# Optimization experiments

Measured on AMD Instinct MI355X. Metric: run time of the kernel, lower is better.

## Reference

```python
"""One inference step of a hybrid causal decoder trunk (DEPTH layers) serving two request groups with shared weights.

Layer (macaron, adaLN-conditioned, pre-RMSNorm):
  x += 0.5 * gate1 * SwiGLU1(mod1(RMSNorm(x)))
  x += gate2 * TokenMix(mod2(RMSNorm(x)))
  x += 0.5 * gate3 * SwiGLU2(mod3(RMSNorm(x)))
  mod_i(h) = h * (1 + scale_i) + shift_i, with (shift, scale, gate) = adaLN(c)
TokenMix: one combined input projection -> [q,k,v (12 heads x 64) | u, v (512 each, 4 channel groups) | gate_a, gate_b (D each)]
  branch A: dilated sliding-window attention, head groups (window, dilation) = (128,1),(512,4),(2048,16), 4 heads each,
            keys at distances 0, d, 2d, ..., window (causal), group outputs weighted by their softmax denominators (LongNet).
  branch B: gMLP spatial gating, u * (W_s LN(v) + b) inside 128-position chunks, W_s lower-triangular per channel group.
  merged = sigmoid(gate_a) * (A @ W_a) + sigmoid(gate_b) * (B @ W_b); out = merged @ W_o.
Final RMSNorm. No positional encoding (NoPE).

Inputs: x_prompt (BATCH, SEQ, D_MODEL), x_sample (DEC_BATCH, DEC_SEQ, D_MODEL), c_prompt (BATCH, D_MODEL),
  c_sample (DEC_BATCH, D_MODEL), cache_kv_g{0,1,2} (DEPTH, DEC_BATCH, min(W_g, PAST_LEN), 2, 4, 64): last K/V rows of
  each dilated head group (row i = position PAST_LEN - L_g + i, [:, :, 0]=K, [:, :, 1]=V), then the weights.
Output tuple:
  (y_prompt (BATCH, SEQ, D_MODEL),
   y_sample (DEC_BATCH, DEC_SEQ, D_MODEL),
   kv_g0_prompt (DEPTH, BATCH, min(128, SEQ), 2, 4, 64),
   kv_g1_prompt (DEPTH, BATCH, min(512, SEQ), 2, 4, 64),
   kv_g2_prompt (DEPTH, BATCH, min(2048, SEQ), 2, 4, 64),
   vrows_prompt (DEPTH, BATCH, CHUNK, D_GMLP)      -- normalised v rows of the current (last) chunk,
   kv_g0_sample (DEPTH, DEC_BATCH, min(128, PAST_LEN + DEC_SEQ), 2, 4, 64),
   kv_g1_sample (DEPTH, DEC_BATCH, min(512, PAST_LEN + DEC_SEQ), 2, 4, 64),
   kv_g2_sample (DEPTH, DEC_BATCH, min(2048, PAST_LEN + DEC_SEQ), 2, 4, 64),
   vrows_sample (DEPTH, DEC_BATCH, DEC_SEQ, D_GMLP)  -- v rows of the new chunk started at PAST_LEN)
"""
import jax, jax.numpy as jnp
from jax import lax

D_MODEL = 1024
BATCH = 16
SEQ = 4096
DEPTH = 1
DEC_BATCH = 128
DEC_SEQ = 1
PAST_LEN = 8192

HEAD_DIM = 64
HEADS_PER_GROUP = 4
DIL_GROUPS = ((128, 1), (512, 4), (2048, 16))
N_HEADS_A = HEADS_PER_GROUP * len(DIL_GROUPS)
D_ATTN = N_HEADS_A * HEAD_DIM
D_GMLP = 512
GMLP_GROUPS = 4
GMLP_GROUP_DIM = D_GMLP // GMLP_GROUPS
CHUNK = 128
D_FF = 2816
N_ADA = 9
EPS = 1e-6
IN_SPLITS = (D_ATTN, 2 * D_ATTN, 3 * D_ATTN, 3 * D_ATTN + D_GMLP, 3 * D_ATTN + 2 * D_GMLP,
             3 * D_ATTN + 2 * D_GMLP + D_MODEL)
D_IN = 3 * D_ATTN + 2 * D_GMLP + 2 * D_MODEL


def rms_norm(x, g):
    xf = x.astype(jnp.float32)
    r = lax.rsqrt(jnp.mean(xf * xf, axis=-1, keepdims=True) + EPS)
    return (xf * r).astype(x.dtype) * g


def layer_norm(x, g, b):
    xf = x.astype(jnp.float32)
    mu = jnp.mean(xf, axis=-1, keepdims=True)
    var = jnp.mean(jnp.square(xf - mu), axis=-1, keepdims=True)
    return ((xf - mu) * lax.rsqrt(var + EPS)).astype(x.dtype) * g + b


def swiglu(h, w_up, w_down):
    a, b = jnp.split(h @ w_up, 2, axis=-1)
    return (jax.nn.silu(a) * b) @ w_down


def dilated_attn_prompt(q, k, v, window, dil):
    """Causal dilated window attention over a full sequence.
    q, k, v: (B, S, H, dh). Query t reads keys t - n*dil, n = 0..window//dil.
    Positions are split by residue mod dil; on each strided subsequence the pattern is a
    129-key band, evaluated in 128-row blocks against (previous block, own block).
    Returns out (B, S, H, dh) and log-sum-exp (B, S, H) in float32."""
    B, S, H, dh = q.shape
    nk = window // dil
    span = nk * dil
    s_pad = -(-S // span) * span
    nb = s_pad // span

    def to_blocks(t):
        t = jnp.pad(t, ((0, 0), (0, s_pad - S), (0, 0), (0, 0)))
        return t.reshape(B, nb, nk, dil, H, dh).transpose(0, 3, 4, 1, 2, 5)

    def with_prev(t):
        prev = jnp.pad(t, ((0, 0), (0, 0), (0, 0), (1, 0), (0, 0), (0, 0)))[:, :, :, :-1]
        return jnp.concatenate([prev, t], axis=4)

    qb = to_blocks(q)
    k2 = with_prev(to_blocks(k))
    v2 = with_prev(to_blocks(v))
    s = jnp.einsum("brhnid,brhnjd->brhnij", qb, k2,
                   preferred_element_type=jnp.float32) * (dh ** -0.5)
    i = jnp.arange(nk)[:, None]
    j = jnp.arange(2 * nk)[None, :]
    band = (j >= i) & (j <= i + nk)
    not_before_start = (jnp.arange(nb) > 0)[:, None, None] | (j >= nk)[None]
    mask = band[None] & not_before_start
    s = jnp.where(mask, s, -jnp.inf)
    lse = jax.nn.logsumexp(s, axis=-1)
    p = jnp.exp(s - lse[..., None]).astype(v.dtype)
    o = jnp.einsum("brhnij,brhnjd->brhnid", p, v2)
    o = o.transpose(0, 3, 4, 1, 2, 5).reshape(B, s_pad, H, dh)[:, :S]
    lse = lse.transpose(0, 3, 4, 1, 2).reshape(B, s_pad, H)[:, :S]
    return o, lse


def dilated_attn_sample(q, k_all, v_all, window, dil):
    """q: (Bd, T, H, dh) for the T newest positions; k_all, v_all: (Bd, L + T, H, dh) = window buffer + new rows.
    Keys gathered by stride at local index (L + t) - n*dil, n = 0..window//dil."""
    Bd, T, H, dh = q.shape
    L = k_all.shape[1] - T
    nk = window // dil
    idx = (L + jnp.arange(T))[:, None] - dil * jnp.arange(nk + 1)[None, :]
    valid = idx >= 0
    idx = jnp.maximum(idx, 0)
    kg = k_all[:, idx]
    vg = v_all[:, idx]
    s = jnp.einsum("bthd,btkhd->bthk", q, kg,
                   preferred_element_type=jnp.float32) * (dh ** -0.5)
    s = jnp.where(valid[None, :, None, :], s, -jnp.inf)
    lse = jax.nn.logsumexp(s, axis=-1)
    p = jnp.exp(s - lse[..., None]).astype(v_all.dtype)
    o = jnp.einsum("bthk,btkhd->bthd", p, vg)
    return o, lse


def token_mix(h, caches, w_in, w_ba, w_bb, w_o, v_ln_g, v_ln_b, w_s, b_s):
    B, T, _ = h.shape
    proj = h @ w_in
    q, k, v, u, vb, ga, gb = jnp.split(proj, IN_SPLITS, axis=-1)
    shp = (B, T, N_HEADS_A, HEAD_DIM)
    q, k, v = q.reshape(shp), k.reshape(shp), v.reshape(shp)

    outs, lses, kv_states = [], [], []
    for g, (win, dil) in enumerate(DIL_GROUPS):
        sl = slice(g * HEADS_PER_GROUP, (g + 1) * HEADS_PER_GROUP)
        kv_new = jnp.stack([k[:, :, sl], v[:, :, sl]], axis=2)
        if caches is None:
            kv_all = kv_new
            o, lse = dilated_attn_prompt(q[:, :, sl], k[:, :, sl], v[:, :, sl], win, dil)
        else:
            kv_all = jnp.concatenate([caches[g], kv_new], axis=1)
            o, lse = dilated_attn_sample(q[:, :, sl], kv_all[:, :, 0], kv_all[:, :, 1], win, dil)
        kv_states.append(kv_all[:, kv_all.shape[1] - min(win, kv_all.shape[1]):])
        outs.append(o)
        lses.append(lse)
    wts = jax.nn.softmax(jnp.stack(lses, axis=0), axis=0)
    attn = (jnp.stack(outs, axis=0) * wts[..., None].astype(h.dtype))
    attn = attn.transpose(1, 2, 0, 3, 4).reshape(B, T, D_ATTN)

    vn = layer_norm(vb, v_ln_g, v_ln_b)
    ws = w_s * jnp.tril(jnp.ones((CHUNK, CHUNK), w_s.dtype))
    if caches is None:
        vc = vn.reshape(B, T // CHUNK, CHUNK, GMLP_GROUPS, GMLP_GROUP_DIM)
        mixed = jnp.einsum("gij,bcjgd->bcigd", ws, vc) + b_s.T[None, None, :, :, None]
        v_state = vn[:, T - CHUNK:]
    else:
        vc = vn.reshape(B, T, GMLP_GROUPS, GMLP_GROUP_DIM)
        mixed = jnp.einsum("gij,bjgd->bigd", ws[:, :T, :T], vc) + b_s[:, :T].T[None, :, :, None]
        v_state = vn
    gm = u * mixed.reshape(B, T, D_GMLP)

    merged = jax.nn.sigmoid(ga) * (attn @ w_ba) + jax.nn.sigmoid(gb) * (gm @ w_bb)
    return merged @ w_o, (kv_states[0], kv_states[1], kv_states[2], v_state)


def decoder_layer(x, c, caches, ada_w, ada_b, norm_g, ffn1_up, ffn1_down, w_in, w_ba, w_bb, w_o,
                  v_ln_g, v_ln_b, w_s, b_s, ffn2_up, ffn2_down):
    B = c.shape[0]
    mod = (jax.nn.silu(c) @ ada_w + ada_b).reshape(B, N_ADA, D_MODEL)[:, None]

    def pre(i, t):
        return rms_norm(t, norm_g[i]) * (1 + mod[:, :, 3 * i + 1]) + mod[:, :, 3 * i]

    x = x + 0.5 * mod[:, :, 2] * swiglu(pre(0, x), ffn1_up, ffn1_down)
    y, states = token_mix(pre(1, x), caches, w_in, w_ba, w_bb, w_o, v_ln_g, v_ln_b, w_s, b_s)
    x = x + mod[:, :, 5] * y
    x = x + 0.5 * mod[:, :, 8] * swiglu(pre(2, x), ffn2_up, ffn2_down)
    return x, states


def setup_inputs(seed: int = 0) -> dict:
    key = jax.random.key(seed)
    ks = jax.random.split(key, 24)
    f32 = jnp.float32

    def nrm(k, shape, scale):
        return jax.random.normal(k, shape, f32) * scale

    lens = [min(w, PAST_LEN) for w, _ in DIL_GROUPS]
    return {
        "x_prompt": nrm(ks[0], (BATCH, SEQ, D_MODEL), 1.0),
        "x_sample": nrm(ks[1], (DEC_BATCH, DEC_SEQ, D_MODEL), 1.0),
        "c_prompt": nrm(ks[2], (BATCH, D_MODEL), 1.0),
        "c_sample": nrm(ks[3], (DEC_BATCH, D_MODEL), 1.0),
        "cache_kv_g0": nrm(ks[4], (DEPTH, DEC_BATCH, lens[0], 2, HEADS_PER_GROUP, HEAD_DIM), 1.0),
        "cache_kv_g1": nrm(ks[5], (DEPTH, DEC_BATCH, lens[1], 2, HEADS_PER_GROUP, HEAD_DIM), 1.0),
        "cache_kv_g2": nrm(ks[6], (DEPTH, DEC_BATCH, lens[2], 2, HEADS_PER_GROUP, HEAD_DIM), 1.0),
        "ada_w": nrm(ks[7], (DEPTH, D_MODEL, N_ADA * D_MODEL), 0.5 * D_MODEL ** -0.5),
        "ada_b": nrm(ks[8], (DEPTH, N_ADA * D_MODEL), 0.02),
        "norm_g": 1.0 + nrm(ks[9], (DEPTH, 3, D_MODEL), 0.02),
        "ffn1_up": nrm(ks[10], (DEPTH, D_MODEL, 2 * D_FF), D_MODEL ** -0.5),
        "ffn1_down": nrm(ks[11], (DEPTH, D_FF, D_MODEL), D_FF ** -0.5),
        "w_in": nrm(ks[12], (DEPTH, D_MODEL, D_IN), D_MODEL ** -0.5),
        "w_branch_a": nrm(ks[13], (DEPTH, D_ATTN, D_MODEL), D_ATTN ** -0.5),
        "w_branch_b": nrm(ks[14], (DEPTH, D_GMLP, D_MODEL), D_GMLP ** -0.5),
        "w_out": nrm(ks[15], (DEPTH, D_MODEL, D_MODEL), D_MODEL ** -0.5),
        "v_ln_g": 1.0 + nrm(ks[16], (DEPTH, D_GMLP), 0.02),
        "v_ln_b": nrm(ks[17], (DEPTH, D_GMLP), 0.02),
        "w_spatial": nrm(ks[18], (DEPTH, GMLP_GROUPS, CHUNK, CHUNK), CHUNK ** -0.5),
        "b_spatial": 1.0 + nrm(ks[19], (DEPTH, GMLP_GROUPS, CHUNK), 0.02),
        "ffn2_up": nrm(ks[20], (DEPTH, D_MODEL, 2 * D_FF), D_MODEL ** -0.5),
        "ffn2_down": nrm(ks[21], (DEPTH, D_FF, D_MODEL), D_FF ** -0.5),
        "final_g": 1.0 + nrm(ks[22], (D_MODEL,), 0.02),
    }


def reference(x_prompt, x_sample, c_prompt, c_sample, cache_kv_g0, cache_kv_g1, cache_kv_g2,
              ada_w, ada_b, norm_g, ffn1_up, ffn1_down, w_in, w_branch_a, w_branch_b, w_out,
              v_ln_g, v_ln_b, w_spatial, b_spatial, ffn2_up, ffn2_down, final_g):
    hp, hs = x_prompt, x_sample
    st_p, st_s = [], []
    for l in range(DEPTH):
        weights = (ada_w[l], ada_b[l], norm_g[l], ffn1_up[l], ffn1_down[l], w_in[l], w_branch_a[l],
                   w_branch_b[l], w_out[l], v_ln_g[l], v_ln_b[l], w_spatial[l], b_spatial[l],
                   ffn2_up[l], ffn2_down[l])
        hp, sp = decoder_layer(hp, c_prompt, None, *weights)
        hs, ss = decoder_layer(hs, c_sample, (cache_kv_g0[l], cache_kv_g1[l], cache_kv_g2[l]), *weights)
        st_p.append(sp)
        st_s.append(ss)
    y_prompt = rms_norm(hp, final_g)
    y_sample = rms_norm(hs, final_g)
    kv_g0_prompt = jnp.stack([s[0] for s in st_p])
    kv_g1_prompt = jnp.stack([s[1] for s in st_p])
    kv_g2_prompt = jnp.stack([s[2] for s in st_p])
    vrows_prompt = jnp.stack([s[3] for s in st_p])
    kv_g0_sample = jnp.stack([s[0] for s in st_s])
    kv_g1_sample = jnp.stack([s[1] for s in st_s])
    kv_g2_sample = jnp.stack([s[2] for s in st_s])
    vrows_sample = jnp.stack([s[3] for s in st_s])
    return (y_prompt, y_sample, kv_g0_prompt, kv_g1_prompt, kv_g2_prompt, vrows_prompt,
            kv_g0_sample, kv_g1_sample, kv_g2_sample, vrows_sample)
```

## Files before the change

### kernel.hip

```cpp
#include <hip/hip_runtime.h>
#include <cstdio>
#include <cstdint>

#define LAS __attribute__((address_space(3)))
#define GAS __attribute__((address_space(1)))
typedef unsigned short bf16_t;
typedef short bf16x8 __attribute__((ext_vector_type(8)));
typedef short s16x4 __attribute__((ext_vector_type(4)));
typedef float f32x4 __attribute__((ext_vector_type(4)));
typedef float f32x2 __attribute__((ext_vector_type(2)));
typedef float f32x16 __attribute__((ext_vector_type(16)));
typedef unsigned u32x4 __attribute__((ext_vector_type(4)));
typedef unsigned u32x2 __attribute__((ext_vector_type(2)));
typedef GAS unsigned gu32;

#ifndef SIMPLE_GEMM
#define SIMPLE_GEMM 0
#endif

constexpr int D = 1024, NB = 16, SEQ = 4096, MP = NB * SEQ  , DB = 128  , MPAD = MP + 256;
constexpr int FF = 2816, DIN = 5376, DATT = 768, DG = 512, KAG = DATT + DG  , NADA = 9 * D;
constexpr int NMOD = NB + DB;
constexpr float EPS = 1e-6f;
constexpr size_t O_YP = 0, O_YS = 67108864, O_KV0P = 67239936, O_KV1P = 68288512, O_KV2P = 72482816, O_VRP = 89260032,
                 O_KV0S = 90308608, O_KV1S = 98697216, O_KV2S = 132251648, O_VRS = 266469376, O_END = 266534912;

__device__ __forceinline__ unsigned cvt_pk_bf16(float lo, float hi) { unsigned r; asm volatile("v_cvt_pk_bf16_f32 %0, %1, %2" : "=v"(r) : "v"(lo), "v"(hi)); return r; }
__device__ __forceinline__ float bf2f(unsigned short b) { return __uint_as_float((unsigned)b << 16); }
__device__ __forceinline__ float bflo(unsigned w) { return __uint_as_float(w << 16); }
__device__ __forceinline__ float bfhi(unsigned w) { return __uint_as_float(w & 0xffff0000u); }
__device__ __forceinline__ float fast_rcp(float x) { return __builtin_amdgcn_rcpf(x); }
__device__ __forceinline__ float sigmoidf_(float x) { return fast_rcp(1.0f + __builtin_amdgcn_exp2f(-1.44269504089f * x)); }
__device__ __forceinline__ float siluf_(float x) { return x * sigmoidf_(x); }

namespace pg8 {
#define PG8_LAS __attribute__((address_space(3)))
constexpr int BM = 256, BK = 64, HALF = 128, HTB = HALF * BK * 2  , STAGE_BYTES = 8 * HTB, NXCD = 8, WGM = 8;

__host__ __device__ __forceinline__ int lds_byte(int r, int c) { const int st = (r >> 4) * 2 + (c >> 5), rr = r & 15, cc = c & 31, ob = rr * 64 + cc * 2; return st * 1024 + (ob ^ (((ob >> 9) & 1) << 5)); }
__host__ __device__ __forceinline__ void stage_rc(int b, int& R, int& C) { const int st = b / 1024, sb = b % 1024, swz = sb ^ (((sb >> 9) & 1) << 5); R = (st >> 1) * 16 + swz / 64; C = (st & 1) * 32 + (swz % 64) / 2; }
__host__ __device__ __forceinline__ int perm32(int rho) { const int n = rho >> 4, i = rho & 15; return 8 * (i >> 2) + 4 * n + (i & 3); }

struct Unit { int pm, pn; };
struct Gemm { const bf16_t* A; const bf16_t* Bt; int M, N, K; };

struct StaticOrder {
    int nM, nN, nwg, G, c;
    __host__ __device__ void init(int M, int N, int G_, int c_) { nM = M / BM; nN = N / BM; nwg = nM * nN; G = G_; c = c_; }
    __host__ __device__ bool next(int i, Unit& u) const {
        const long L = (long)i * G + c; if (L >= nwg) return false;
        int wgid = (int)L; { const int q = nwg / NXCD, r = nwg % NXCD, xcd = wgid % NXCD, off = wgid / NXCD; wgid = (xcd < r ? xcd * (q + 1) : r * (q + 1) + (xcd - r) * q) + off; }
        const int nig = WGM * nN, gid = wgid / nig, fm = gid * WGM, gsz = (nM - fm) < WGM ? (nM - fm) : WGM;
        u.pm = fm + ((wgid % nig) % gsz); u.pn = (wgid % nig) / gsz; return true;
    }
    __device__ __forceinline__ void a_ready(const Unit&) const {}
    __device__ __forceinline__ void done(const Unit&) const {}
};


struct EpiUp {
    static constexpr bool PERM = true, AFTER_DRAIN = false; static constexpr int MID_T = 0;
    bf16_t* H;
    __device__ __forceinline__ void operator()(const f32x4 (&acc)[2][2][4][2], const Unit& u, int wr, int wc, int fr, int fq) const {
        const int row0 = u.pm * BM + wr * 64 + fr, col0 = u.pn * HALF + wc * 32 + 8 * fq;
#pragma unroll
        for (int ai = 0; ai < 2; ++ai)
#pragma unroll
            for (int m = 0; m < 4; ++m) {
                const f32x4 a0 = acc[ai][0][m][0], a1 = acc[ai][0][m][1], b0 = acc[ai][1][m][0], b1 = acc[ai][1][m][1];
                u32x4 w;
                w.x = cvt_pk_bf16(siluf_(a0[0]) * b0[0], siluf_(a0[1]) * b0[1]); w.y = cvt_pk_bf16(siluf_(a0[2]) * b0[2], siluf_(a0[3]) * b0[3]);
                w.z = cvt_pk_bf16(siluf_(a1[0]) * b1[0], siluf_(a1[1]) * b1[1]); w.w = cvt_pk_bf16(siluf_(a1[2]) * b1[2], siluf_(a1[3]) * b1[3]);
                *(u32x4*)(H + (size_t)(row0 + ai * HALF + m * 16) * FF + col0) = w;
            }
    }
};
struct EpiResid {
    static constexpr bool PERM = false, AFTER_DRAIN = false; static constexpr int MID_T = 0;
    const float* base; float* out; const float* mod; int gate_idx; float gs;
    __device__ __forceinline__ void operator()(const f32x4 (&acc)[2][2][4][2], const Unit& u, int wr, int wc, int fr, int fq) const {
        const int row0 = u.pm * BM + wr * 64 + fr, col0 = u.pn * BM + wc * 32 + 4 * fq;
        const float* gp = mod + (size_t)(u.pm >> 4) * NADA + gate_idx * D + col0;
        f32x4 gv[2][2];
#pragma unroll
        for (int bj = 0; bj < 2; ++bj)
#pragma unroll
            for (int n = 0; n < 2; ++n) gv[bj][n] = *(const f32x4*)(gp + bj * HALF + n * 16) * gs;
#pragma unroll
        for (int ai = 0; ai < 2; ++ai)
#pragma unroll
            for (int m = 0; m < 4; ++m) { const size_t off = (size_t)(row0 + ai * HALF + m * 16) * D + col0;
#pragma unroll
                for (int bj = 0; bj < 2; ++bj)
#pragma unroll
                    for (int n = 0; n < 2; ++n) { const f32x4 bs = *(const f32x4*)(base + off + bj * HALF + n * 16); *(f32x4*)(out + off + bj * HALF + n * 16) = bs + gv[bj][n] * acc[ai][bj][m][n]; } }
    }
};
struct EpiProj {
    static constexpr bool PERM = true, AFTER_DRAIN = false; static constexpr int MID_T = 0;
    bf16_t *QKV, *U, *VB, *SA, *SB; float* out;
    __device__ __forceinline__ void operator()(const f32x4 (&acc)[2][2][4][2], const Unit& u, int wr, int wc, int fr, int fq) const {
        const int pn = u.pn, row0 = u.pm * BM + wr * 64 + fr, c8 = wc * 32 + 8 * fq;
        bf16_t* dst; int ld; bool sig = false;
        if (pn < 9) { dst = QKV + pn * BM; ld = 3 * DATT; }
        else if (pn < 11) { dst = U + (pn - 9) * BM; ld = DG; }
        else if (pn < 13) { dst = VB + (pn - 11) * BM; ld = DG; }
        else if (pn < 17) { dst = SA + (pn - 13) * BM; ld = D; sig = true; }
        else { dst = SB + (pn - 17) * BM; ld = D; sig = true; }
#pragma unroll
        for (int ai = 0; ai < 2; ++ai)
#pragma unroll
            for (int m = 0; m < 4; ++m) { bf16_t* rowp = dst + (size_t)(row0 + ai * HALF + m * 16) * ld + c8;
#pragma unroll
                for (int bj = 0; bj < 2; ++bj) { f32x4 v0 = acc[ai][bj][m][0], v1 = acc[ai][bj][m][1];
                    if (sig) {
#pragma unroll
                        for (int e = 0; e < 4; ++e) { v0[e] = sigmoidf_(v0[e]); v1[e] = sigmoidf_(v1[e]); } }
                    u32x4 w; w.x = cvt_pk_bf16(v0[0], v0[1]); w.y = cvt_pk_bf16(v0[2], v0[3]); w.z = cvt_pk_bf16(v1[0], v1[1]); w.w = cvt_pk_bf16(v1[2], v1[3]);
                    *(u32x4*)(rowp + bj * HALF) = w; } }
        if (pn >= 3 && pn < 9) {
            const int g = (pn - 3) % 3, isv = (pn >= 6) ? 1 : 0, win = 128 << (2 * g), b = u.pm >> 4, t0 = (u.pm & 15) * BM;
            if (t0 + BM > SEQ - win) {
                const size_t obase = (g == 0 ? O_KV0P : (g == 1 ? O_KV1P : O_KV2P)) + (size_t)b * win * 512 + isv * 256 + c8;
#pragma unroll
                for (int ai = 0; ai < 2; ++ai)
#pragma unroll
                    for (int m = 0; m < 4; ++m) { const int i = t0 + ai * HALF + wr * 64 + m * 16 + fr - (SEQ - win);
                        if (i >= 0) { float* p = out + obase + (size_t)i * 512;
#pragma unroll
                            for (int bj = 0; bj < 2; ++bj) { *(f32x4*)(p + bj * HALF) = acc[ai][bj][m][0]; *(f32x4*)(p + bj * HALF + 4) = acc[ai][bj][m][1]; } } }
            }
        }
    }
};
struct EpiMerge {
    static constexpr bool PERM = true, AFTER_DRAIN = false; static constexpr int MID_T = DATT / 64;
    const bf16_t *SA, *SB; bf16_t* MG;
    __device__ __forceinline__ void mid(f32x4 (&acc)[2][2][4][2], const Unit& u, int wr, int wc, int fr, int fq) const {
        int row0 = u.pm * BM + wr * 64 + fr; const int col0 = u.pn * BM + wc * 32 + 8 * fq;
        asm volatile("" : "+v"(row0));
#pragma unroll
        for (int ai = 0; ai < 2; ++ai)
#pragma unroll
            for (int m = 0; m < 4; ++m) { const size_t off = (size_t)(row0 + ai * HALF + m * 16) * D + col0;
#pragma unroll
                for (int bj = 0; bj < 2; ++bj) { const u32x4 a = *(const u32x4*)(SA + off + bj * HALF), b = *(const u32x4*)(SB + off + bj * HALF);
                    f32x4 r0, r1;
                    r0[0] = bflo(a.x) * fast_rcp(bflo(b.x)); r0[1] = bfhi(a.x) * fast_rcp(bfhi(b.x)); r0[2] = bflo(a.y) * fast_rcp(bflo(b.y)); r0[3] = bfhi(a.y) * fast_rcp(bfhi(b.y));
                    r1[0] = bflo(a.z) * fast_rcp(bflo(b.z)); r1[1] = bfhi(a.z) * fast_rcp(bfhi(b.z)); r1[2] = bflo(a.w) * fast_rcp(bflo(b.w)); r1[3] = bfhi(a.w) * fast_rcp(bfhi(b.w));
                    acc[ai][bj][m][0] *= r0; acc[ai][bj][m][1] *= r1; } }
    }
    __device__ __forceinline__ void operator()(const f32x4 (&acc)[2][2][4][2], const Unit& u, int wr, int wc, int fr, int fq) const {
        const int row0 = u.pm * BM + wr * 64 + fr, col0 = u.pn * BM + wc * 32 + 8 * fq;
#pragma unroll
        for (int ai = 0; ai < 2; ++ai)
#pragma unroll
            for (int m = 0; m < 4; ++m) { const size_t off = (size_t)(row0 + ai * HALF + m * 16) * D + col0;
#pragma unroll
                for (int bj = 0; bj < 2; ++bj) { const u32x4 b = *(const u32x4*)(SB + off + bj * HALF); const f32x4 v0 = acc[ai][bj][m][0], v1 = acc[ai][bj][m][1];
                    u32x4 w; w.x = cvt_pk_bf16(v0[0] * bflo(b.x), v0[1] * bfhi(b.x)); w.y = cvt_pk_bf16(v0[2] * bflo(b.y), v0[3] * bfhi(b.y));
                    w.z = cvt_pk_bf16(v1[0] * bflo(b.z), v1[1] * bfhi(b.z)); w.w = cvt_pk_bf16(v1[2] * bflo(b.w), v1[3] * bfhi(b.w));
                    *(u32x4*)(MG + off + bj * HALF) = w; } }
    }
};

template <class Epi, class Sched>
__device__ __forceinline__ void gemm_simple(const Gemm g, const Sched& S, const Epi& E) {
    const int tid = threadIdx.x, wid = __builtin_amdgcn_readfirstlane(tid >> 6), lane = tid & 63, wr = wid >> 2, wc = wid & 3, fr = lane & 15, fq = lane >> 4;
    const int K = g.K; Unit cur;
    for (int ui = 0; S.next(ui, cur); ++ui) {
        f32x4 acc[2][2][4][2];
#pragma unroll
        for (int a = 0; a < 2; ++a)
#pragma unroll
            for (int b = 0; b < 2; ++b)
#pragma unroll
                for (int m = 0; m < 4; ++m)
#pragma unroll
                    for (int n = 0; n < 2; ++n) acc[a][b][m][n] = (f32x4){0.f, 0.f, 0.f, 0.f};
        const bf16_t* ap = g.A + (size_t)(cur.pm * BM + wr * 64 + fr) * K + 8 * fq;
        const bf16_t* bp[2];
#pragma unroll
        for (int n = 0; n < 2; ++n) bp[n] = g.Bt + (size_t)(cur.pn * BM + wc * 32 + (Epi::PERM ? perm32(16 * n + fr) : 16 * n + fr)) * K + 8 * fq;
        for (int t = 0; t < K / 32; ++t) {
            if constexpr (Epi::MID_T > 0) { if (t == 2 * Epi::MID_T) E.mid(acc, cur, wr, wc, fr, fq); }
            bf16x8 Af[2][4], Bf[2][2];
#pragma unroll
            for (int ai = 0; ai < 2; ++ai)
#pragma unroll
                for (int m = 0; m < 4; ++m) Af[ai][m] = *(const bf16x8*)(ap + (size_t)(ai * HALF + m * 16) * K + t * 32);
#pragma unroll
            for (int bj = 0; bj < 2; ++bj)
#pragma unroll
                for (int n = 0; n < 2; ++n) Bf[bj][n] = *(const bf16x8*)(bp[n] + (size_t)(bj * HALF) * K + t * 32);
#pragma unroll
            for (int ai = 0; ai < 2; ++ai)
#pragma unroll
                for (int bj = 0; bj < 2; ++bj)
#pragma unroll
                    for (int m = 0; m < 4; ++m)
#pragma unroll
                        for (int n = 0; n < 2; ++n) acc[ai][bj][m][n] = __builtin_amdgcn_mfma_f32_16x16x32_bf16(Bf[bj][n], Af[ai][m], acc[ai][bj][m][n], 0, 0, 0);
        }
        E(acc, cur, wr, wc, fr, fq);
    }
}

template <class Epi, class Sched, bool ALIGN_EPI = false, bool SP2 = false>
__device__ __forceinline__ void gemm_phase(PG8_LAS unsigned char* lds, const Gemm g, const Sched& S, const Epi& E) {
    const int tid = threadIdx.x, wid = __builtin_amdgcn_readfirstlane(tid >> 6), lane = tid & 63, wr = wid >> 2, wc = wid & 3, fr = lane & 15, fq = lane >> 4;
    const int K = g.K, nt = K / BK;
    unsigned voffA[2], voffB[2];
#pragma unroll
    for (int i = 0; i < 2; ++i) { int R, C; stage_rc(tid * 16 + i * 8192, R, C); const int Rb = Epi::PERM ? ((R & ~31) + perm32(R & 31)) : R;
        voffA[i] = (unsigned)(R * K + C) * 2u; voffB[i] = (unsigned)(Rb * K + C) * 2u; }
    const size_t kstep = (size_t)(BK * 2);
    const size_t hstep = (size_t)HALF * K * 2;
    const size_t tstep = 2 * hstep;
    const unsigned ldsw = (unsigned)wid * 1024u;
    const int aoff = lds_byte(wr * 64 + fr, fq * 8), boff = lds_byte(wc * 32 + fr, fq * 8);
#define PG8_SA(b, h) (((b) * 2 + (h)) * HTB)
#define PG8_SB(b, h) ((4 + (b) * 2 + (h)) * HTB)
#define PG8_STAGE(bufoff, gbase, voff) do { _Pragma("unroll") for (int _i = 0; _i < 2; ++_i) \
        __builtin_amdgcn_global_load_lds((const unsigned*)((const char*)(gbase) + (voff)[_i]), (PG8_LAS unsigned*)(lds + (bufoff) + ldsw + _i * 8192), 16, 0, 0); } while (0)
#define PG8_LDA(dst, b, h) do { _Pragma("unroll") for (int m = 0; m < 4; ++m) _Pragma("unroll") for (int k = 0; k < 2; ++k) dst[m][k] = *(const PG8_LAS bf16x8*)(lds + PG8_SA(b, h) + aoff + m * 2048 + k * 1024); } while (0)
#define PG8_LDB(dst, b, h) do { _Pragma("unroll") for (int n = 0; n < 2; ++n) _Pragma("unroll") for (int k = 0; k < 2; ++k) dst[n][k] = *(const PG8_LAS bf16x8*)(lds + PG8_SB(b, h) + boff + n * 2048 + k * 1024); } while (0)
#define PG8_MMA(ai, bj, At, Bt) do { __builtin_amdgcn_s_setprio(1); _Pragma("unroll") for (int m = 0; m < 4; ++m) _Pragma("unroll") for (int n = 0; n < 2; ++n) _Pragma("unroll") for (int k = 0; k < 2; ++k) \
        acc[ai][bj][m][n] = __builtin_amdgcn_mfma_f32_16x16x32_bf16(Bt[n][k], At[m][k], acc[ai][bj][m][n], 0, 0, 0); __builtin_amdgcn_s_setprio(0); } while (0)
#define PG8_WAIT_V(n) asm volatile("s_waitcnt vmcnt(" #n ")" ::: "memory")
#define PG8_WAIT_L(n) asm volatile("s_waitcnt lgkmcnt(" #n ")" ::: "memory")
#define PG8_BAR __builtin_amdgcn_s_barrier()
#define PG8_SCHED __builtin_amdgcn_sched_barrier(0)
    Unit cur, nxt; int ui = 0;
    if (!S.next(0, cur)) return;
    f32x4 acc[2][2][4][2];
#pragma unroll
    for (int a = 0; a < 2; ++a)
#pragma unroll
        for (int b = 0; b < 2; ++b)
#pragma unroll
            for (int m = 0; m < 4; ++m)
#pragma unroll
                for (int n = 0; n < 2; ++n) acc[a][b][m][n] = (f32x4){0.f, 0.f, 0.f, 0.f};
    bf16x8 At[4][2], B0[2][2], B1[2][2];
    const char* cA = (const char*)g.A + (size_t)cur.pm * tstep; const char* cB = (const char*)g.Bt + (size_t)cur.pn * tstep;
    S.a_ready(cur);
    if constexpr (SP2) {
        PG8_STAGE(PG8_SB(0, 0), cB, voffB); PG8_STAGE(PG8_SB(0, 1), cB + hstep, voffB); PG8_STAGE(PG8_SA(0, 0), cA, voffA); PG8_STAGE(PG8_SA(0, 1), cA + hstep, voffA);
        if (wr == 1) PG8_BAR;
        PG8_WAIT_V(2); PG8_BAR;
        PG8_STAGE(PG8_SB(1, 0), cB + kstep, voffB); PG8_STAGE(PG8_SA(1, 0), cA + kstep, voffA); PG8_STAGE(PG8_SB(1, 1), cB + hstep + kstep, voffB);
        PG8_WAIT_V(6); PG8_BAR;
    } else {
        PG8_STAGE(PG8_SB(0, 0), cB, voffB); PG8_STAGE(PG8_SA(0, 0), cA, voffA); PG8_STAGE(PG8_SB(0, 1), cB + hstep, voffB); PG8_STAGE(PG8_SA(0, 1), cA + hstep, voffA);
        if (wr == 1) PG8_BAR;
        PG8_WAIT_V(4); PG8_BAR;
        PG8_STAGE(PG8_SB(1, 0), cB + kstep, voffB); PG8_STAGE(PG8_SA(1, 0), cA + kstep, voffA); PG8_STAGE(PG8_SB(1, 1), cB + hstep + kstep, voffB);
        PG8_WAIT_V(6); PG8_BAR;
    }
    for (;;) {
        const bool has_next = S.next(ui + 1, nxt);
        const char* nA = has_next ? (const char*)g.A + (size_t)nxt.pm * tstep : cA; const char* nB = has_next ? (const char*)g.Bt + (size_t)nxt.pn * tstep : cB;
        for (int t = 0; t < nt; t += 2) {
            const bool last = (t == nt - 2);
            if constexpr (Epi::MID_T > 0) { if (t == Epi::MID_T) E.mid(acc, cur, wr, wc, fr, fq); }
            const char* a1 = cA + (size_t)(t + 1) * kstep;
            const char* a2 = last ? nA : cA + (size_t)(t + 2) * kstep; const char* b2 = last ? nB : cB + (size_t)(t + 2) * kstep;
            const char* a3 = a2 + kstep; const char* b3 = b2 + kstep;
            if (last && has_next) S.a_ready(nxt);
            if constexpr (SP2) {
            PG8_LDB(B0, 0, 0); PG8_LDB(B1, 0, 1); PG8_SCHED; PG8_LDA(At, 0, 0); PG8_STAGE(PG8_SA(1, 1), a1 + hstep, voffA);
            PG8_WAIT_V(8); PG8_WAIT_L(0); PG8_BAR; PG8_MMA(0, 0, At, B0); PG8_MMA(0, 1, At, B1); PG8_BAR; PG8_SCHED;
            PG8_LDA(At, 0, 1); PG8_STAGE(PG8_SB(0, 0), b2, voffB); PG8_STAGE(PG8_SB(0, 1), b2 + hstep, voffB); PG8_STAGE(PG8_SA(0, 0), a2, voffA);
            PG8_WAIT_V(8); PG8_WAIT_L(0); PG8_BAR; PG8_MMA(1, 0, At, B0); PG8_MMA(1, 1, At, B1); PG8_BAR; PG8_SCHED;
            PG8_LDB(B0, 1, 0); PG8_LDB(B1, 1, 1); PG8_SCHED; PG8_LDA(At, 1, 0); PG8_STAGE(PG8_SA(0, 1), a2 + hstep, voffA);
            PG8_WAIT_V(8); PG8_WAIT_L(0); PG8_BAR; PG8_MMA(0, 0, At, B0); PG8_MMA(0, 1, At, B1); PG8_BAR; PG8_SCHED;
            PG8_LDA(At, 1, 1); PG8_STAGE(PG8_SB(1, 0), b3, voffB); PG8_STAGE(PG8_SB(1, 1), b3 + hstep, voffB); PG8_STAGE(PG8_SA(1, 0), a3, voffA);
            PG8_WAIT_V(8); PG8_WAIT_L(0); PG8_BAR; PG8_MMA(1, 0, At, B0); PG8_MMA(1, 1, At, B1); PG8_BAR; PG8_SCHED;
            } else {
            PG8_LDB(B0, 0, 0); PG8_SCHED; PG8_LDA(At, 0, 0); PG8_STAGE(PG8_SA(1, 1), a1 + hstep, voffA);
            PG8_WAIT_L(8); PG8_BAR; PG8_WAIT_L(0); PG8_MMA(0, 0, At, B0); PG8_BAR; PG8_SCHED;
            PG8_LDB(B1, 0, 1); PG8_STAGE(PG8_SB(0, 0), b2, voffB);
            PG8_BAR; PG8_WAIT_L(0); PG8_MMA(0, 1, At, B1); PG8_BAR;
            PG8_LDA(At, 0, 1); PG8_STAGE(PG8_SA(0, 0), a2, voffA);
            PG8_BAR; PG8_WAIT_L(0); PG8_MMA(1, 0, At, B0); PG8_BAR; PG8_SCHED;
            PG8_STAGE(PG8_SB(0, 1), b2 + hstep, voffB);
            PG8_WAIT_V(6); PG8_BAR; PG8_MMA(1, 1, At, B1); PG8_BAR;
            PG8_LDB(B0, 1, 0); PG8_SCHED; PG8_LDA(At, 1, 0); PG8_STAGE(PG8_SA(0, 1), a2 + hstep, voffA);
            PG8_WAIT_L(8); PG8_BAR; PG8_WAIT_L(0); PG8_MMA(0, 0, At, B0); PG8_BAR; PG8_SCHED;
            PG8_LDB(B1, 1, 1); PG8_STAGE(PG8_SB(1, 0), b3, voffB);
            PG8_BAR; PG8_WAIT_L(0); PG8_MMA(0, 1, At, B1); PG8_BAR;
            PG8_LDA(At, 1, 1); PG8_STAGE(PG8_SA(1, 0), a3, voffA);
            PG8_BAR; PG8_WAIT_L(0); PG8_MMA(1, 0, At, B0); PG8_BAR; PG8_SCHED;
            PG8_STAGE(PG8_SB(1, 1), b3 + hstep, voffB);
            PG8_WAIT_V(6); PG8_BAR; PG8_MMA(1, 1, At, B1); PG8_BAR;
            }
        }
        if constexpr (ALIGN_EPI) { if (wr == 0) PG8_BAR; }
        if constexpr (!Epi::AFTER_DRAIN) { E(acc, cur, wr, wc, fr, fq); S.done(cur); }
        if (!has_next) break;
#pragma unroll
        for (int a = 0; a < 2; ++a)
#pragma unroll
            for (int b = 0; b < 2; ++b)
#pragma unroll
                for (int m = 0; m < 4; ++m)
#pragma unroll
                    for (int n = 0; n < 2; ++n) acc[a][b][m][n] = (f32x4){0.f, 0.f, 0.f, 0.f};
        cur = nxt; cA = nA; cB = nB; ++ui;
        if constexpr (ALIGN_EPI) { if (wr == 1) PG8_BAR; }
    }
    PG8_WAIT_V(0);
    if constexpr (!ALIGN_EPI) { if (wr == 0) PG8_BAR; }
    PG8_BAR;
    if constexpr (Epi::AFTER_DRAIN) { E.fused(acc, cur, wr, wc, fr, fq, lds, wid, lane); S.done(cur); }
#undef PG8_SA
#undef PG8_SB
#undef PG8_STAGE
#undef PG8_LDA
#undef PG8_LDB
#undef PG8_MMA
#undef PG8_WAIT_V
#undef PG8_WAIT_L
#undef PG8_BAR
#undef PG8_SCHED
}
}

constexpr int NWAVES = 8;
constexpr int NPH = 15;
#ifndef MK_SEGS
#define MK_SEGS {0, NPH}
#endif
constexpr int SEGS[] = MK_SEGS;
constexpr int N_LAUNCHES = (int)(sizeof(SEGS) / sizeof(int)) / 2;
static_assert(N_LAUNCHES >= 1 && N_LAUNCHES <= 16, "1..16 launch segments");

constexpr size_t MiB = 1u << 20;
constexpr size_t WS_CTL = 0, CTL_ZERO_BYTES = 1 * MiB;
constexpr size_t WS_W1U = 2 * MiB, WS_W1D = 13 * MiB, WS_WIN = 19 * MiB, WS_WAB = 30 * MiB, WS_WO = 33 * MiB, WS_W2U = 35 * MiB, WS_W2D = 46 * MiB, WS_ADAW = 52 * MiB;
constexpr size_t WS_AADA = 70 * MiB;
constexpr size_t WS_MOD = 71 * MiB;
constexpr size_t WS_WSP = 77 * MiB;
constexpr size_t WS_XS = 78 * MiB;
constexpr size_t WS_PROJS = 79 * MiB;
constexpr size_t WS_LSE = 82 * MiB;
constexpr size_t WS_XN = 96 * MiB;
constexpr size_t WS_H = 226 * MiB;
constexpr size_t WS_QKV = 226 * MiB;
constexpr size_t WS_U = 514 * MiB;
constexpr size_t WS_VB = 580 * MiB;
constexpr size_t WS_SA = 644 * MiB, WS_SB = 772 * MiB;
constexpr size_t WS_AG = 900 * MiB;
constexpr size_t WS_MG = 1062 * MiB;
constexpr size_t WS_END = 1192 * MiB;
static_assert(WS_W1U + (size_t)2 * FF * D * 2 <= WS_W1D && WS_W1D + (size_t)D * FF * 2 <= WS_WIN && WS_WIN + (size_t)DIN * D * 2 <= WS_WAB && WS_WAB + (size_t)D * KAG * 2 <= WS_WO && WS_WO + (size_t)D * D * 2 <= WS_W2U, "ws map 1");
static_assert(WS_W2U + (size_t)2 * FF * D * 2 <= WS_W2D && WS_W2D + (size_t)D * FF * 2 <= WS_ADAW && WS_ADAW + (size_t)NADA * D * 2 <= WS_AADA && WS_MOD + (size_t)NMOD * NADA * 4 <= WS_WSP, "ws map 2");
static_assert(WS_PROJS + (size_t)DB * DIN * 4 <= WS_LSE && WS_LSE + (size_t)MP * 12 * 4 <= WS_XN && WS_XN + (size_t)MPAD * D * 2 <= WS_H && WS_H + (size_t)MPAD * FF * 2 <= WS_VB, "ws map 3");
static_assert(WS_QKV + (size_t)MP * 2304 * 2 <= WS_U && WS_U + (size_t)MP * DG * 2 <= WS_VB && WS_VB + (size_t)MP * DG * 2 <= WS_SA && WS_SA + (size_t)MP * D * 2 <= WS_SB && WS_SB + (size_t)MP * D * 2 <= WS_AG, "ws map 4");
static_assert(WS_AG + (size_t)MPAD * KAG * 2 <= WS_MG && WS_MG + (size_t)MPAD * D * 2 <= WS_END, "ws map 5");
constexpr int CW_BAR = 4096;

constexpr int RING_OFF = 0, RING_BYTES = 131072;
constexpr int LDSCTL_OFF = RING_BYTES, MISC_OFF = LDSCTL_OFF + 320;
constexpr int SMP_OFF = RING_BYTES + 1024;
constexpr int LDS_BYTES = 147456;
static_assert(MISC_OFF + 128 <= SMP_OFF && SMP_OFF + 10240 <= LDS_BYTES, "LDS map");

#define RLX_AGENT __ATOMIC_RELAXED, __HIP_MEMORY_SCOPE_AGENT
#define LDS_WAIT() asm volatile("s_waitcnt lgkmcnt(0)" ::: "memory")
#define VM_WAIT() asm volatile("s_waitcnt vmcnt(0)" ::: "memory")

#define XB_TMO      128
#define XB_XCNT(j)  (256  + 64 * (j))
#define XB_XSUB(j)  (1280 + 64 * (j))
#define XB_XGEN(j)  (2304 + 64 * (j))
#define XB_TOP      3328
#define XB_TOPGEN   3392
#define XCD_BAR_WORDS 3456
#define XB_SPIN_CAP (1u << 18)

__device__ __forceinline__ unsigned xb_ld(unsigned* p)              { return __hip_atomic_load(p, __ATOMIC_RELAXED, __HIP_MEMORY_SCOPE_AGENT); }
__device__ __forceinline__ unsigned xb_add(unsigned* p, unsigned v) { return __hip_atomic_fetch_add(p, v, __ATOMIC_RELAXED, __HIP_MEMORY_SCOPE_AGENT); }
__device__ __forceinline__ unsigned xb_xcc_id() { return (unsigned)__builtin_amdgcn_s_getreg((3 << 11) | 20) & 0xFu; }
#define XB_SPIN(cond, bar) do { unsigned _sp = 0; while (cond) { __builtin_amdgcn_s_sleep(1); \
    if ((++_sp & 255u) == 0u) { if (xb_ld(&(bar)[XB_TMO])) break; if (_sp > XB_SPIN_CAP) { atomicAdd(&(bar)[XB_TMO], 1u); break; } } } } while (0)

struct XcdBarrier {
    unsigned* bar; unsigned x;
    volatile LAS unsigned* st;
};

__device__ __forceinline__ XcdBarrier xcd_barrier_post(unsigned* bar, volatile LAS unsigned* st) {
    XcdBarrier b; b.bar = bar; b.x = xb_xcc_id(); b.st = st;
    if (threadIdx.x == 0) (void)xb_add(&bar[XB_XCNT(b.x)], 1u);
    return b;
}
__device__ __forceinline__ void xcd_barrier_complete(unsigned* bar, unsigned x, unsigned& nloc, unsigned& nx) {
    const unsigned G = gridDim.x * gridDim.y * gridDim.z;
    unsigned sum, cnt, mine, sp = 0u;
    for (;;) {
        sum = 0u; cnt = 0u; mine = 0u;
#pragma unroll
        for (unsigned j = 0; j < 16; ++j) { const unsigned c = xb_ld(&bar[XB_XCNT(j)]); sum += c; cnt += (c > 0u) ? 1u : 0u; mine = (j == x) ? c : mine; }
        if (sum == G) break;
        __builtin_amdgcn_s_sleep(1);
        if ((++sp & 255u) == 0u) { if (xb_ld(&bar[XB_TMO])) break; if (sp > XB_SPIN_CAP) { atomicAdd(&bar[XB_TMO], 1u); break; } }
    }
    nloc = mine > 0u ? mine : 1u; nx = cnt > 0u ? cnt : 1u;
}

__device__ __forceinline__ void xcd_barrier(const XcdBarrier& b) {
    asm volatile("s_waitcnt vmcnt(0)" ::: "memory");
    __syncthreads();
    if (threadIdx.x == 0) {
        unsigned* bar = b.bar;
        __builtin_amdgcn_s_waitcnt(0);
        unsigned nloc = b.st[0], nx = b.st[1];
        if (nloc == 0u) { xcd_barrier_complete(bar, b.x, nloc, nx); b.st[0] = nloc; b.st[1] = nx; }
        const unsigned old = xb_add(&bar[XB_XSUB(b.x)], 1u);
        const unsigned gen = old / nloc;
        if (old + 1u == (gen + 1u) * nloc) {
            __builtin_amdgcn_fence(__ATOMIC_RELEASE, "agent");
            asm volatile("s_waitcnt vmcnt(0)" ::: "memory");
            const unsigned og = xb_add(&bar[XB_TOP], 1u);
            const unsigned tg = og / nx;
            if (og + 1u == (tg + 1u) * nx) xb_add(&bar[XB_TOPGEN], 1u);
            else XB_SPIN(xb_ld(&bar[XB_TOPGEN]) == tg, bar);
            __builtin_amdgcn_fence(__ATOMIC_ACQUIRE, "agent");
            xb_add(&bar[XB_XGEN(b.x)], 1u);
            asm volatile("s_waitcnt vmcnt(0)" ::: "memory");
        } else {
            XB_SPIN(xb_ld(&bar[XB_XGEN(b.x)]) == gen, bar);
            __builtin_amdgcn_fence(__ATOMIC_ACQUIRE, "agent");
            asm volatile("s_waitcnt vmcnt(0)" ::: "memory");
        }
    }
    __syncthreads();
}

__device__ __forceinline__ float wave_sum(float v) {
#pragma unroll
    for (int o = 1; o < 64; o <<= 1) v += __shfl_xor(v, o);
    return v;
}
__device__ __forceinline__ float wave_max(float v) {
#pragma unroll
    for (int o = 1; o < 64; o <<= 1) v = fmaxf(v, __shfl_xor(v, o));
    return v;
}
__device__ __forceinline__ unsigned offb(unsigned row, unsigned ch) { return 256u * row + 16u * (ch ^ (((row & 3u) << 2) | ((row >> 2) & 3u))); }
typedef short v4i16_t __attribute__((ext_vector_type(4)));
__device__ __forceinline__ s16x4 tr_read(LAS unsigned char* p) { return __builtin_bit_cast(s16x4, __builtin_amdgcn_ds_read_tr16_b64_v4i16((LAS v4i16_t*)p)); }
__device__ __forceinline__ int crow(int reg, int h) { return (reg & 3) + 8 * (reg >> 2) + 4 * h; }
#define MFMA32(a, b, c) __builtin_amdgcn_mfma_f32_32x32x16_bf16((a), (b), (c), 0, 0, 0)
#define MFMA16(a, b, c) __builtin_amdgcn_mfma_f32_16x16x32_bf16((a), (b), (c), 0, 0, 0)

struct Args { const float* in[23]; float* out; unsigned char* ws; int ph_lo, ph_hi, li, pad; };

__device__ __forceinline__ void p0_transpose_item(const float* W, int K, int N, bf16_t* WT, int ldt, int koff, int mode, LAS float* scr, int item, int lane) {
    const int nblk = N / 32, kb = item / nblk, nb = item % nblk, k0 = 64 * kb, n0 = 32 * nb;
#pragma unroll 8
    for (int i = 0; i < 32; ++i) { const int kk = 2 * i + (lane >> 5); scr[kk * 33 + (lane & 31)] = W[(size_t)(k0 + kk) * N + n0 + (lane & 31)]; }
    LDS_WAIT(); asm volatile("" ::: "memory");
    int rbase = n0;
    if (mode == 1) { const int j = n0 >= FF ? n0 - FF : n0; rbase = 256 * (j >> 7) + (j & 127) + (n0 >= FF ? 128 : 0); }
    const int c = lane & 7;
#pragma unroll
    for (int j = 0; j < 4; ++j) { const int n = (lane >> 3) + 8 * j; const LAS float* s = scr + (8 * c) * 33 + n;
        u32x4 o; o.x = cvt_pk_bf16(s[0 * 33], s[1 * 33]); o.y = cvt_pk_bf16(s[2 * 33], s[3 * 33]); o.z = cvt_pk_bf16(s[4 * 33], s[5 * 33]); o.w = cvt_pk_bf16(s[6 * 33], s[7 * 33]);
        *(u32x4*)(WT + (size_t)(rbase + n) * ldt + koff + k0 + 8 * c) = o; }
    LDS_WAIT(); asm volatile("" ::: "memory");
}
__device__ __forceinline__ void kv_copy(const float* cache, float* outp, int L, size_t gt, size_t NT) {
    const size_t n4 = (size_t)DB * L * 128;
    const f32x4* src = (const f32x4*)cache + 128; f32x4* dst = (f32x4*)outp;
    for (size_t i = gt; i < n4; i += 4 * NT) {
        f32x4 v[4]; bool ok[4];
#pragma unroll
        for (int j = 0; j < 4; ++j) { const size_t k = i + j * NT; ok[j] = k < n4 && (int)((k >> 7) % (size_t)L) != L - 1; if (ok[j]) v[j] = __builtin_nontemporal_load(src + k); }
#pragma unroll
        for (int j = 0; j < 4; ++j) { const size_t k = i + j * NT; if (ok[j]) __builtin_nontemporal_store(v[j], dst + k); }
    }
}

template <int NBF>
__device__ __forceinline__ void skinny_dot(f32x4 (&acc)[NBF], const bf16_t* ap, const bf16_t* bp0, const bf16_t* bp1, int nsteps) {
    for (int s = 0; s < nsteps; s += 8) {
        bf16x8 a[8], b0[8], b1[8];
#pragma unroll
        for (int j = 0; j < 8; ++j) { a[j] = *(const bf16x8*)(ap + (s + j) * 32); b0[j] = *(const bf16x8*)(bp0 + (s + j) * 32); if (NBF > 1) b1[j] = *(const bf16x8*)(bp1 + (s + j) * 32); }
#pragma unroll
        for (int j = 0; j < 8; ++j) { acc[0] = MFMA16(b0[j], a[j], acc[0]); if (NBF > 1) acc[1] = MFMA16(b1[j], a[j], acc[1]); }
    }
}

__device__ __forceinline__ void norm_mod_rows(const float* X, const float* XSmp, const float* gain, const float* mod, int idx, bf16_t* XN, int gw, int NGW, int lane) {
    for (int blk = gw; blk < MP / 32 + DB; blk += NGW) {
        const bool smp = blk >= MP / 32;
        const int b = smp ? NB + (blk - MP / 32) : (blk >> 7);
        const float* mp = mod + (size_t)b * NADA + (3 * idx) * D;
        f32x4 ca[4], cs[4];
#pragma unroll
        for (int j = 0; j < 4; ++j) { const int col = 4 * lane + 256 * j; const f32x4 gg = *(const f32x4*)(gain + col), sc = *(const f32x4*)(mp + D + col); ca[j] = gg * (sc + 1.0f); cs[j] = *(const f32x4*)(mp + col); }
        const int nrows = smp ? 1 : 32;
        const float* src = smp ? XSmp + (size_t)(blk - MP / 32) * D : X + (size_t)blk * 32 * D;
        bf16_t* dst = XN + (smp ? (size_t)(MP + blk - MP / 32) : (size_t)blk * 32) * D;
        for (int rr = 0; rr < nrows; ++rr) {
            f32x4 v[4]; float ss = 0.f;
#pragma unroll
            for (int j = 0; j < 4; ++j) { v[j] = *(const f32x4*)(src + (size_t)rr * D + 4 * lane + 256 * j); ss += (v[j][0] * v[j][0] + v[j][1] * v[j][1]) + (v[j][2] * v[j][2] + v[j][3] * v[j][3]); }
            const float r = __builtin_amdgcn_rsqf(wave_sum(ss) * (1.0f / D) + EPS);
#pragma unroll
            for (int j = 0; j < 4; ++j) { const f32x4 o = v[j] * r * ca[j] + cs[j]; u32x2 w; w.x = cvt_pk_bf16(o[0], o[1]); w.y = cvt_pk_bf16(o[2], o[3]); *(u32x2*)(dst + (size_t)rr * D + 4 * lane + 256 * j) = w; }
        }
    }
}
__device__ __forceinline__ void final_norm_rows(float* Y, const float* XSmp, float* YS, const float* gain, int gw, int NGW, int lane) {
    f32x4 cg[4];
#pragma unroll
    for (int j = 0; j < 4; ++j) cg[j] = *(const f32x4*)(gain + 4 * lane + 256 * j);
    for (int blk = gw; blk < MP / 32 + DB; blk += NGW) {
        const bool smp = blk >= MP / 32;
        const int nrows = smp ? 1 : 32;
        const float* src = smp ? XSmp + (size_t)(blk - MP / 32) * D : Y + (size_t)blk * 32 * D;
        float* dst = smp ? YS + (size_t)(blk - MP / 32) * D : Y + (size_t)blk * 32 * D;
        for (int rr = 0; rr < nrows; ++rr) {
            f32x4 v[4]; float ss = 0.f;
#pragma unroll
            for (int j = 0; j < 4; ++j) { v[j] = *(const f32x4*)(src + (size_t)rr * D + 4 * lane + 256 * j); ss += (v[j][0] * v[j][0] + v[j][1] * v[j][1]) + (v[j][2] * v[j][2] + v[j][3] * v[j][3]); }
            const float r = __builtin_amdgcn_rsqf(wave_sum(ss) * (1.0f / D) + EPS);
#pragma unroll
            for (int j = 0; j < 4; ++j) *(f32x4*)(dst + (size_t)rr * D + 4 * lane + 256 * j) = v[j] * r * cg[j];
        }
    }
}

struct AttnUnit { int hp, g, b, dsh, r, n, head0; size_t tok0; };
__device__ __forceinline__ AttnUnit attn_decode(int unit) {
    AttnUnit a; a.hp = unit & 1; const int rn = (unit >> 1) & 31, gb = unit >> 6; a.g = gb % 3; a.b = gb / 3;
    a.dsh = 2 * a.g; const int dil = 1 << a.dsh; a.r = rn & (dil - 1); a.n = rn >> a.dsh; a.tok0 = (size_t)a.b * SEQ + a.r; a.head0 = 4 * a.g + 2 * a.hp; return a;
}
__device__ __forceinline__ void attn_load(const bf16_t* QKV, int unit, int tid, u32x4 (&kreg)[8], u32x4 (&vreg)[8]) {
    const AttnUnit a = attn_decode(unit);
    const int jj_lo = (a.n == 0) ? 128 : 0;
#pragma unroll
    for (int it = 0; it < 8; ++it) {
        const int cid = it * 512 + tid, row = cid >> 4, ch = cid & 15;
        if (row >= jj_lo) {
            const size_t tok = a.tok0 + ((size_t)((a.n - 1) * 128 + row) << a.dsh);
            const bf16_t* src = QKV + tok * 2304 + a.head0 * 64 + ch * 8;
            kreg[it] = *(const u32x4*)(src + DATT); vreg[it] = *(const u32x4*)(src + 2 * DATT);
        }
    }
}
__device__ __forceinline__ void attn_load_q(const bf16_t* QKV, int unit, int wave, int lane, bf16x8 (&qf)[4]) {
    const AttnUnit a = attn_decode(unit);
    const int hsel = wave >> 2, qsub = wave & 3, ql = lane & 31, h = lane >> 5;
    const size_t tokq = a.tok0 + ((size_t)(a.n * 128 + 32 * qsub + ql) << a.dsh);
    const bf16_t* qp = QKV + tokq * 2304 + (a.head0 + hsel) * 64 + 8 * h;
#pragma unroll
    for (int dc = 0; dc < 4; ++dc) qf[dc] = *(const bf16x8*)(qp + 16 * dc);
}
__device__ __forceinline__ void attn_write(LAS unsigned char* lds, int unit, int tid, const u32x4 (&kreg)[8], const u32x4 (&vreg)[8]) {
    const AttnUnit a = attn_decode(unit);
    const int jj_lo = (a.n == 0) ? 128 : 0;
    LAS unsigned char* Kimg = lds; LAS unsigned char* Vimg = lds + 65536;
#pragma unroll
    for (int it = 0; it < 8; ++it) {
        const int cid = it * 512 + tid, row = cid >> 4, ch = cid & 15;
        if (row >= jj_lo) { *(LAS u32x4*)(Kimg + offb(row, ch)) = kreg[it]; *(LAS u32x4*)(Vimg + offb(row, ch)) = vreg[it]; }
    }
}
__device__ __forceinline__ void attn_compute(LAS unsigned char* lds, bf16_t* AG, float* LSE, int unit, int wave, int lane, const bf16x8 (&qf)[4]) {
    const AttnUnit a = attn_decode(unit);
    const int n = a.n;
    LAS unsigned char* Kimg = lds; LAS unsigned char* Vimg = lds + 65536;
    const int hsel = wave >> 2, qsub = wave & 3, ql = lane & 31, h = lane >> 5;
    const int q4 = (lane & 15) >> 2, p4 = lane & 3, blk = (lane >> 4) & 1;
    const size_t tokq = a.tok0 + ((size_t)(n * 128 + 32 * qsub + ql) << a.dsh);
    const float cs = 0.125f * 1.44269504089f;
    f32x16 o0, o1;
#pragma unroll
    for (int i = 0; i < 16; ++i) { o0[i] = 0.f; o1[i] = 0.f; }
    float m = -INFINITY, l = 0.f;
#pragma unroll
    for (int tt = 0; tt < 5; ++tt) {
        const int jt = qsub + tt;
        if (!(n == 0 && jt < 4)) {
            f32x16 s;
#pragma unroll
            for (int i = 0; i < 16; ++i) s[i] = 0.f;
#pragma unroll
            for (int dc = 0; dc < 4; ++dc) { const bf16x8 kf = *(const LAS bf16x8*)(Kimg + offb(32 * jt + ql, hsel * 8 + 2 * dc + h)); s = MFMA32(kf, qf[dc], s); }
            float tm = -INFINITY;
#pragma unroll
            for (int i = 0; i < 16; ++i) { const int kr = crow(i, h); bool ok = true; if (tt == 0) ok = (kr >= ql); if (tt == 4) ok = (kr <= ql); s[i] = ok ? s[i] : -INFINITY; tm = fmaxf(tm, s[i]); }
            tm = fmaxf(tm, __shfl_xor(tm, 32));
            const float mn = fmaxf(m, tm), alpha = __builtin_amdgcn_exp2f((m - mn) * cs), mc = mn * cs;
            m = mn;
            float ps = 0.f;
#pragma unroll
            for (int i = 0; i < 16; ++i) { const float p = __builtin_amdgcn_exp2f(s[i] * cs - mc); s[i] = p; ps += p; }
            l = l * alpha + ps;
#pragma unroll
            for (int i = 0; i < 16; ++i) { o0[i] *= alpha; o1[i] *= alpha; }
#pragma unroll
            for (int ks = 0; ks < 2; ++ks) {
                u32x4 pw;
                pw.x = cvt_pk_bf16(s[8 * ks + 0], s[8 * ks + 1]); pw.y = cvt_pk_bf16(s[8 * ks + 2], s[8 * ks + 3]);
                pw.z = cvt_pk_bf16(s[8 * ks + 4], s[8 * ks + 5]); pw.w = cvt_pk_bf16(s[8 * ks + 6], s[8 * ks + 7]);
                const bf16x8 pf = __builtin_bit_cast(bf16x8, pw);
                const int row0 = 32 * jt + 16 * ks + 4 * h + q4;
#pragma unroll
                for (int c = 0; c < 2; ++c) {
                    const int chv = hsel * 8 + 4 * c + 2 * blk + (p4 >> 1);
                    const s16x4 lo = tr_read(Vimg + offb(row0, chv) + 8 * (p4 & 1)), hi = tr_read(Vimg + offb(row0 + 8, chv) + 8 * (p4 & 1));
                    const bf16x8 vf = __builtin_shufflevector(lo, hi, 0, 1, 2, 3, 4, 5, 6, 7);
                    if (c == 0) o0 = MFMA32(vf, pf, o0); else o1 = MFMA32(vf, pf, o1);
                }
            }
        }
    }
    l += __shfl_xor(l, 32);
    const float inv = 1.0f / l;
    bf16_t* op = AG + tokq * KAG + (a.head0 + hsel) * 64 + 4 * h;
#pragma unroll
    for (int gq = 0; gq < 4; ++gq) {
        u32x2 w0, w1;
        w0.x = cvt_pk_bf16(o0[4 * gq] * inv, o0[4 * gq + 1] * inv); w0.y = cvt_pk_bf16(o0[4 * gq + 2] * inv, o0[4 * gq + 3] * inv);
        w1.x = cvt_pk_bf16(o1[4 * gq] * inv, o1[4 * gq + 1] * inv); w1.y = cvt_pk_bf16(o1[4 * gq + 2] * inv, o1[4 * gq + 3] * inv);
        *(u32x2*)(op + 8 * gq) = w0; *(u32x2*)(op + 32 + 8 * gq) = w1;
    }
    if (h == 0) LSE[tokq * 12 + a.head0 + hsel] = m * 0.125f + __logf(l);
}
__device__ __forceinline__ void attn_prompt_phase(LAS unsigned char* lds, const bf16_t* QKV, bf16_t* AG, float* LSE, int vcu, int G, int tid, int wave, int lane) {
    constexpr int NU = NB * 3 * 32 * 2;
    u32x4 kreg[8], vreg[8]; bf16x8 qn[4], qc[4];
    int u = vcu;
    if (u < NU) { attn_load(QKV, u, tid, kreg, vreg); attn_load_q(QKV, u, wave, lane, qn); }
    while (u < NU) {
        attn_write(lds, u, tid, kreg, vreg);
#pragma unroll
        for (int dc = 0; dc < 4; ++dc) qc[dc] = qn[dc];
        __syncthreads();
        const int un = u + G;
        if (un < NU) { attn_load(QKV, un, tid, kreg, vreg); attn_load_q(QKV, un, wave, lane, qn); }
        attn_compute(lds, AG, LSE, u, wave, lane, qc);
        __syncthreads();
        u = un;
    }
}

__device__ __forceinline__ void gmlp_phase(LAS unsigned char* lds, const bf16_t* VB, const bf16_t* U, const bf16_t* WSP, const float* bsp, const float* lng, const float* lnb, bf16_t* AG, float* out,
                                           int vcu, int G, int wave, int lane) {
    const int grp = wave >> 1, ql = lane & 31, h = lane >> 5, q4 = (lane & 15) >> 2, p4 = lane & 3, blk = (lane >> 4) & 1;
    bf16x8 bw[20];
    {
        const bf16_t* wg = WSP + (size_t)grp * 128 * 128 + 8 * h;
        int idx = 0;
#pragma unroll
        for (int s = 0; s < 8; ++s)
#pragma unroll
            for (int it = s >> 1; it < 4; ++it) { bw[idx] = *(const bf16x8*)(wg + (size_t)(32 * it + ql) * 128 + 16 * s); ++idx; }
    }
    const f32x4 g0 = *(const f32x4*)(lng + 8 * lane), g1 = *(const f32x4*)(lng + 8 * lane + 4), b0 = *(const f32x4*)(lnb + 8 * lane), b1 = *(const f32x4*)(lnb + 8 * lane + 4);
    for (int unit = vcu; unit < NB * 32; unit += G) {
        const int b = unit >> 5, c = unit & 31;
        const size_t tokb = (size_t)b * SEQ + c * 128;
        {
            LAS unsigned char* img = lds + (lane >> 4) * 32768;
            u32x4 xr[16];
#pragma unroll
            for (int jr = 0; jr < 16; ++jr) xr[jr] = *(const u32x4*)(VB + (tokb + 16 * wave + jr) * DG + 8 * lane);
#pragma unroll
            for (int jr = 0; jr < 16; ++jr) {
                const int j = 16 * wave + jr; const u32x4 x = xr[jr];
                f32x4 v0, v1; v0[0] = bflo(x.x); v0[1] = bfhi(x.x); v0[2] = bflo(x.y); v0[3] = bfhi(x.y); v1[0] = bflo(x.z); v1[1] = bfhi(x.z); v1[2] = bflo(x.w); v1[3] = bfhi(x.w);
                const float mean = wave_sum((v0[0] + v0[1]) + (v0[2] + v0[3]) + (v1[0] + v1[1]) + (v1[2] + v1[3])) * (1.0f / DG);
                v0 = v0 - mean; v1 = v1 - mean;
                const float var = wave_sum((v0[0] * v0[0] + v0[1] * v0[1]) + (v0[2] * v0[2] + v0[3] * v0[3]) + (v1[0] * v1[0] + v1[1] * v1[1]) + (v1[2] * v1[2] + v1[3] * v1[3])) * (1.0f / DG);
                const float rstd = __builtin_amdgcn_rsqf(var + EPS);
                v0 = v0 * rstd * g0 + b0; v1 = v1 * rstd * g1 + b1;
                if (c == 31) { float* vo = out + O_VRP + ((size_t)b * 128 + j) * DG + 8 * lane; *(f32x4*)vo = v0; *(f32x4*)(vo + 4) = v1; }
                u32x4 w; w.x = cvt_pk_bf16(v0[0], v0[1]); w.y = cvt_pk_bf16(v0[2], v0[3]); w.z = cvt_pk_bf16(v1[0], v1[1]); w.w = cvt_pk_bf16(v1[2], v1[3]);
                *(LAS u32x4*)(img + offb(j, lane & 15)) = w;
            }
        }
        __syncthreads();
        LAS unsigned char* img = lds + grp * 32768;
#pragma unroll 1
        for (int cc = 0; cc < 2; ++cc) {
            const int c32 = (wave & 1) * 2 + cc;
            f32x16 acc[4];
#pragma unroll
            for (int it = 0; it < 4; ++it)
#pragma unroll
                for (int i = 0; i < 16; ++i) acc[it][i] = 0.f;
            const int chv = 4 * c32 + 2 * blk + (p4 >> 1);
            int idx = 0;
#pragma unroll
            for (int s = 0; s < 8; ++s) {
                const int row0 = 16 * s + 8 * h + q4;
                const s16x4 lo = tr_read(img + offb(row0, chv) + 8 * (p4 & 1)), hi = tr_read(img + offb(row0 + 4, chv) + 8 * (p4 & 1));
                const bf16x8 af = __builtin_shufflevector(lo, hi, 0, 1, 2, 3, 4, 5, 6, 7);
#pragma unroll
                for (int it = s >> 1; it < 4; ++it) { acc[it] = MFMA32(af, bw[idx], acc[it]); ++idx; }
            }
#pragma unroll
            for (int it = 0; it < 4; ++it) {
                const int i = 32 * it + ql; const float bias = bsp[grp * 128 + i];
                const size_t tok = tokb + i;
                const bf16_t* up = U + tok * DG + grp * 128 + 32 * c32 + 4 * h;
                bf16_t* gp = AG + tok * KAG + DATT + grp * 128 + 32 * c32 + 4 * h;
#pragma unroll
                for (int gq = 0; gq < 4; ++gq) { const u32x2 uu = *(const u32x2*)(up + 8 * gq);
                    u32x2 w; w.x = cvt_pk_bf16(bflo(uu.x) * (acc[it][4 * gq] + bias), bfhi(uu.x) * (acc[it][4 * gq + 1] + bias)); w.y = cvt_pk_bf16(bflo(uu.y) * (acc[it][4 * gq + 2] + bias), bfhi(uu.y) * (acc[it][4 * gq + 3] + bias));
                    *(u32x2*)(gp + 8 * gq) = w; }
            }
        }
        __syncthreads();
    }
}

__device__ __forceinline__ void sample_unit(LAS unsigned char* lds, const float* PROJS, const float* c0, const float* c1, const float* c2, const float* wsp, const float* bsp, const float* lng, const float* lnb,
                                            bf16_t* AG, float* out, int b, int tid, int wave, int lane) {
    LAS float* qs = (LAS float*)(lds + SMP_OFF) + wave * 64;
    LAS float* ps = (LAS float*)(lds + SMP_OFF + 2048) + wave * 128;
    LAS float* osh = (LAS float*)(lds + SMP_OFF + 6144);
    LAS float* lsv = (LAS float*)(lds + SMP_OFF + 9216);
    const float* pr = PROJS + (size_t)b * DIN;
#pragma unroll 1
    for (int head = wave; head < 12; head += 8) {
        const int g = head >> 2, hh = head & 3, dsh = 2 * g, L = 128 << dsh;
        const float* cg = (g == 0 ? c0 : (g == 1 ? c1 : c2)) + (size_t)b * L * 512;
        const float qv = pr[head * 64 + lane];
        qs[lane] = qv;
        LDS_WAIT(); asm volatile("" ::: "memory");
        float sc[2];
#pragma unroll
        for (int kk = 0; kk < 2; ++kk) {
            const float* kp = cg + ((size_t)(lane + 64 * kk) << dsh) * 512 + hh * 64;
            float d = 0.f;
#pragma unroll
            for (int j = 0; j < 16; ++j) { const f32x4 kv = *(const f32x4*)(kp + 4 * j); const f32x4 q4v = *(const LAS f32x4*)(qs + 4 * j); d += (kv[0] * q4v[0] + kv[1] * q4v[1]) + (kv[2] * q4v[2] + kv[3] * q4v[3]); }
            sc[kk] = d * 0.125f;
        }
        const float snew = wave_sum(qv * pr[DATT + head * 64 + lane]) * 0.125f;
        const float mx = wave_max(fmaxf(fmaxf(sc[0], sc[1]), snew));
        const float p0 = __expf(sc[0] - mx), p1 = __expf(sc[1] - mx), pn = __expf(snew - mx);
        const float l = wave_sum(p0 + p1) + pn;
        ps[lane] = p0; ps[lane + 64] = p1;
        LDS_WAIT(); asm volatile("" ::: "memory");
        {
            const int ks = lane >> 4, dq = lane & 15;
            const float* vp = cg + 256 + hh * 64 + 4 * dq;
            f32x4 o4 = (f32x4){0.f, 0.f, 0.f, 0.f};
            if (ks == 0) o4 = *(const f32x4*)(pr + 2 * DATT + head * 64 + 4 * dq) * pn;
#pragma unroll 8
            for (int it = 0; it < 32; ++it) { const int m = 4 * it + ks; o4 += *(const f32x4*)(vp + ((size_t)m << dsh) * 512) * ps[m]; }
#pragma unroll
            for (int e = 0; e < 4; ++e) { float t = o4[e]; t += __shfl_xor(t, 16); t += __shfl_xor(t, 32); o4[e] = t; }
            if (ks == 0) *(LAS f32x4*)(osh + head * 64 + 4 * dq) = o4 * (1.0f / l);
        }
        if (lane == 0) lsv[head] = mx + __logf(l);
        LDS_WAIT(); asm volatile("" ::: "memory");
    }
    __syncthreads();
    for (int t = tid; t < DATT; t += NWAVES * 64) {
        const int head = t >> 6, hh = head & 3, g = head >> 2;
        const float l0 = lsv[hh], l1 = lsv[4 + hh], l2 = lsv[8 + hh], m = fmaxf(l0, fmaxf(l1, l2));
        const float e0 = __expf(l0 - m), e1 = __expf(l1 - m), e2 = __expf(l2 - m);
        const float w = (g == 0 ? e0 : (g == 1 ? e1 : e2)) / (e0 + e1 + e2);
        AG[(size_t)(MP + b) * KAG + t] = (bf16_t)(cvt_pk_bf16(osh[t] * w, 0.f) & 0xffffu);
    }
    if (wave == 4) {
        const int grp = lane >> 4;
        f32x4 v0 = *(const f32x4*)(pr + 2816 + 8 * lane), v1 = *(const f32x4*)(pr + 2816 + 8 * lane + 4);
        const float mean = wave_sum((v0[0] + v0[1]) + (v0[2] + v0[3]) + (v1[0] + v1[1]) + (v1[2] + v1[3])) * (1.0f / DG);
        v0 = v0 - mean; v1 = v1 - mean;
        const float var = wave_sum((v0[0] * v0[0] + v0[1] * v0[1]) + (v0[2] * v0[2] + v0[3] * v0[3]) + (v1[0] * v1[0] + v1[1] * v1[1]) + (v1[2] * v1[2] + v1[3] * v1[3])) * (1.0f / DG);
        const float rstd = __builtin_amdgcn_rsqf(var + EPS);
        v0 = v0 * rstd * *(const f32x4*)(lng + 8 * lane) + *(const f32x4*)(lnb + 8 * lane); v1 = v1 * rstd * *(const f32x4*)(lng + 8 * lane + 4) + *(const f32x4*)(lnb + 8 * lane + 4);
        float* vo = out + O_VRS + (size_t)b * DG + 8 * lane; *(f32x4*)vo = v0; *(f32x4*)(vo + 4) = v1;
        const float w00 = wsp[(size_t)grp * 128 * 128], b00 = bsp[grp * 128];
        const f32x4 u0 = *(const f32x4*)(pr + 2304 + 8 * lane), u1 = *(const f32x4*)(pr + 2304 + 8 * lane + 4);
        const f32x4 m0 = u0 * (v0 * w00 + b00), m1 = u1 * (v1 * w00 + b00);
        u32x4 w; w.x = cvt_pk_bf16(m0[0], m0[1]); w.y = cvt_pk_bf16(m0[2], m0[3]); w.z = cvt_pk_bf16(m1[0], m1[1]); w.w = cvt_pk_bf16(m1[2], m1[3]);
        *(u32x4*)(AG + (size_t)(MP + b) * KAG + DATT + 8 * lane) = w;
    }
    __syncthreads();
}


#define INP(k) (args.in[k])
#define WSB(off) ((bf16_t*)(ws + (off)))
#define WSF(off) ((float*)(ws + (off)))
#define x_prompt INP(0)
#define x_sample INP(1)
#define c_prompt INP(2)
#define c_sample INP(3)
#define cache0 INP(4)
#define cache1 INP(5)
#define cache2 INP(6)
#define ada_w INP(7)
#define ada_b INP(8)
#define norm_g INP(9)
#define ffn1_up INP(10)
#define ffn1_down INP(11)
#define w_in INP(12)
#define w_ba INP(13)
#define w_bb INP(14)
#define w_out INP(15)
#define v_ln_g INP(16)
#define v_ln_b INP(17)
#define w_sp INP(18)
#define b_sp INP(19)
#define ffn2_up INP(20)
#define ffn2_down INP(21)
#define final_g INP(22)
#define W1U WSB(WS_W1U)
#define W1D WSB(WS_W1D)
#define WIN WSB(WS_WIN)
#define WAB WSB(WS_WAB)
#define WO WSB(WS_WO)
#define W2U WSB(WS_W2U)
#define W2D WSB(WS_W2D)
#define ADAW WSB(WS_ADAW)
#define AADA WSB(WS_AADA)
#define MOD WSF(WS_MOD)
#define WSP WSB(WS_WSP)
#define XS WSF(WS_XS)
#define PROJS WSF(WS_PROJS)
#define LSE WSF(WS_LSE)
#define XN WSB(WS_XN)
#define HB WSB(WS_H)
#define QKV WSB(WS_QKV)
#define UB WSB(WS_U)
#define VBB WSB(WS_VB)
#define SA WSB(WS_SA)
#define SB WSB(WS_SB)
#define AG WSB(WS_AG)
#define MG WSB(WS_MG)
#define YP (out + O_YP)
#define LANE_VARS() int tidv = threadIdx.x; asm volatile("" : "+v"(tidv)); const int lane = tidv & 63, fr = lane & 15, fq = lane >> 4; const size_t gt = (size_t)vcu * (NWAVES * 64) + tidv; (void)lane; (void)fr; (void)fq; (void)gt
__global__ void __launch_bounds__(NWAVES * 64, 2) fwd_kernel(Args args) {
    extern __shared__ __attribute__((aligned(16))) unsigned char lds_raw[];
    LAS unsigned char* lds = (LAS unsigned char*)lds_raw;
    const int tid = threadIdx.x, wave = __builtin_amdgcn_readfirstlane(tid >> 6);
    const int G = gridDim.x, bx = blockIdx.x;
    const int vcu = (G % 8 == 0) ? (bx % 8) * (G / 8) + bx / 8 : bx;
    const int gw = vcu * NWAVES + wave, NGW = G * NWAVES;
    const size_t NT = (size_t)G * (NWAVES * 64);
    unsigned char* ws = args.ws;
    unsigned* ctl = (unsigned*)(ws + WS_CTL);
    for (int u = tid; u < (LDS_BYTES - LDSCTL_OFF) / 4; u += NWAVES * 64) ((LAS unsigned*)(lds + LDSCTL_OFF))[u] = 0u;
    __syncthreads();
    volatile LAS unsigned* MISC = (volatile LAS unsigned*)(lds + MISC_OFF);
    XcdBarrier bar; bar.bar = ctl + CW_BAR; bar.x = 0; bar.st = nullptr;
    bar = xcd_barrier_post(ctl + CW_BAR + args.li * XCD_BAR_WORDS, MISC + 8);
#define GRID_BAR() xcd_barrier(bar)
    const int lo = args.ph_lo, hi = args.ph_hi;
#define IN(k) (lo <= (k) && (k) < hi)
#define BOTH(k) (IN(k) && IN((k) + 1))
    float* const out = args.out;
#if SIMPLE_GEMM
#define RUN_GEMM(EPI, g, S, E) pg8::gemm_simple<EPI, pg8::StaticOrder>(g, S, E)
#else
#define RUN_GEMM(EPI, g, S, E) pg8::gemm_phase<EPI, pg8::StaticOrder, true, true>(lds + RING_OFF, g, S, E)
#endif

    if (IN(0)) {
        LANE_VARS();
        LAS float* scr = (LAS float*)(lds + RING_OFF + wave * 16384);
        constexpr int I_ADA = (D / 64) * (NADA / 32), I_UP = (D / 64) * (2 * FF / 32), I_DN = (FF / 64) * (D / 32), I_IN = (D / 64) * (DIN / 32), I_A = (DATT / 64) * (D / 32), I_B = (DG / 64) * (D / 32), I_O = (D / 64) * (D / 32);
        constexpr int NITEMS = I_ADA + 2 * I_UP + 2 * I_DN + I_IN + I_A + I_B + I_O;
        for (int it = gw; it < NITEMS; it += NGW) {
            int r = it;
            if (r < I_ADA) { p0_transpose_item(ada_w, D, NADA, ADAW, D, 0, 0, scr, r, lane); continue; } r -= I_ADA;
            if (r < I_UP) { p0_transpose_item(ffn1_up, D, 2 * FF, W1U, D, 0, 1, scr, r, lane); continue; } r -= I_UP;
            if (r < I_DN) { p0_transpose_item(ffn1_down, FF, D, W1D, FF, 0, 0, scr, r, lane); continue; } r -= I_DN;
            if (r < I_IN) { p0_transpose_item(w_in, D, DIN, WIN, D, 0, 0, scr, r, lane); continue; } r -= I_IN;
            if (r < I_A) { p0_transpose_item(w_ba, DATT, D, WAB, KAG, 0, 0, scr, r, lane); continue; } r -= I_A;
            if (r < I_B) { p0_transpose_item(w_bb, DG, D, WAB, KAG, DATT, 0, scr, r, lane); continue; } r -= I_B;
            if (r < I_O) { p0_transpose_item(w_out, D, D, WO, D, 0, 0, scr, r, lane); continue; } r -= I_O;
            if (r < I_UP) { p0_transpose_item(ffn2_up, D, 2 * FF, W2U, D, 0, 1, scr, r, lane); continue; } r -= I_UP;
            p0_transpose_item(ffn2_down, FF, D, W2D, FF, 0, 0, scr, r, lane);
        }
        for (size_t i = gt; i < (size_t)NMOD * D / 4; i += NT) {
            const f32x4 c = (i < (size_t)NB * D / 4) ? ((const f32x4*)c_prompt)[i] : ((const f32x4*)c_sample)[i - (size_t)NB * D / 4];
            u32x2 w; w.x = cvt_pk_bf16(siluf_(c[0]), siluf_(c[1])); w.y = cvt_pk_bf16(siluf_(c[2]), siluf_(c[3]));
            ((u32x2*)AADA)[i] = w;
        }
        for (size_t i = gt; i < (size_t)4 * 128 * 128 / 4; i += NT) {
            const int j0 = (int)(i & 31) * 4, rr = (int)(i >> 5) & 127;
            const f32x4 v = ((const f32x4*)w_sp)[i];
            u32x2 w; w.x = cvt_pk_bf16(j0 <= rr ? v[0] : 0.f, j0 + 1 <= rr ? v[1] : 0.f); w.y = cvt_pk_bf16(j0 + 2 <= rr ? v[2] : 0.f, j0 + 3 <= rr ? v[3] : 0.f);
            ((u32x2*)WSP)[i] = w;
        }
        kv_copy(cache0, out + O_KV0S, 128, gt, NT);
        kv_copy(cache1, out + O_KV1S, 512, gt, NT);
        kv_copy(cache2, out + O_KV2S, 2048, gt, NT);
        if (BOTH(0)) GRID_BAR();
    }

    if (IN(1)) {
        LANE_VARS();
        for (int it = vcu; it < NADA / 16; it += G)
            for (int rb = wave; rb < NMOD / 16; rb += NWAVES) {
                f32x4 acc[1]; acc[0] = (f32x4){0.f, 0.f, 0.f, 0.f};
                const bf16_t* bp = ADAW + (size_t)(16 * it + fr) * D + 8 * fq;
                skinny_dot<1>(acc, AADA + (size_t)(16 * rb + fr) * D + 8 * fq, bp, bp, D / 32);
                const int col = 16 * it + 4 * fq;
                *(f32x4*)(MOD + (size_t)(16 * rb + fr) * NADA + col) = acc[0] + *(const f32x4*)(ada_b + col);
            }
        if (BOTH(1)) GRID_BAR();
    }

    if (IN(2)) { LANE_VARS(); norm_mod_rows(x_prompt, x_sample, norm_g, MOD, 0, XN, gw, NGW, lane); if (BOTH(2)) GRID_BAR(); }

#define FFN_UP_PHASE(WU) do { \
        for (int it = vcu; it < FF / 16; it += G) {                                      \
            const int j0 = 16 * it, ra = 256 * (j0 >> 7) + (j0 & 127) + fr; \
            f32x4 acc[2]; acc[0] = (f32x4){0.f, 0.f, 0.f, 0.f}; acc[1] = acc[0]; \
            const size_t row = (size_t)MP + 16 * wave + fr; \
            skinny_dot<2>(acc, XN + row * D + 8 * fq, (WU) + (size_t)ra * D + 8 * fq, (WU) + (size_t)(ra + 128) * D + 8 * fq, D / 32); \
            u32x2 w; w.x = cvt_pk_bf16(siluf_(acc[0][0]) * acc[1][0], siluf_(acc[0][1]) * acc[1][1]); w.y = cvt_pk_bf16(siluf_(acc[0][2]) * acc[1][2], siluf_(acc[0][3]) * acc[1][3]); \
            *(u32x2*)(HB + row * FF + j0 + 4 * fq) = w; } \
        pg8::Gemm g{XN, (WU), MP, 2 * FF, D}; pg8::StaticOrder S; S.init(MP, 2 * FF, G, bx); pg8::EpiUp E{HB}; \
        RUN_GEMM(pg8::EpiUp, g, S, E); } while (0)
#define FFN_DOWN_PHASE(WD, BASEP, BASES, GIDX) do { \
        for (int it = vcu; it < D / 16; it += G) { \
            f32x4 acc[1]; acc[0] = (f32x4){0.f, 0.f, 0.f, 0.f}; \
            const int srow = 16 * wave + fr, col = 16 * it + 4 * fq; \
            const bf16_t* bp = (WD) + (size_t)(16 * it + fr) * FF + 8 * fq; \
            skinny_dot<1>(acc, HB + (size_t)(MP + srow) * FF + 8 * fq, bp, bp, FF / 32); \
            const f32x4 gv = *(const f32x4*)(MOD + (size_t)(NB + srow) * NADA + (GIDX) * D + col) * 0.5f; \
            *(f32x4*)(XS + (size_t)srow * D + col) = *(const f32x4*)((BASES) + (size_t)srow * D + col) + gv * acc[0]; } \
        pg8::Gemm g{HB, (WD), MP, D, FF}; pg8::StaticOrder S; S.init(MP, D, G, bx); pg8::EpiResid E{(BASEP), YP, MOD, (GIDX), 0.5f}; \
        RUN_GEMM(pg8::EpiResid, g, S, E); } while (0)

    if (IN(3)) { LANE_VARS(); FFN_UP_PHASE(W1U); if (BOTH(3)) GRID_BAR(); }
    if (IN(4)) { LANE_VARS(); FFN_DOWN_PHASE(W1D, x_prompt, x_sample, 2); if (BOTH(4)) GRID_BAR(); }

    if (IN(5)) { LANE_VARS(); norm_mod_rows(YP, XS, norm_g + D, MOD, 1, XN, gw, NGW, lane); if (BOTH(5)) GRID_BAR(); }

    if (IN(6)) {
        LANE_VARS();
        for (int it = vcu; it < DIN / 16; it += G) {
            f32x4 acc[1]; acc[0] = (f32x4){0.f, 0.f, 0.f, 0.f};
            const int srow = 16 * wave + fr, col = 16 * it + 4 * fq;
            const bf16_t* bp = WIN + (size_t)(16 * it + fr) * D + 8 * fq;
            skinny_dot<1>(acc, XN + (size_t)(MP + srow) * D + 8 * fq, bp, bp, D / 32);
            *(f32x4*)(PROJS + (size_t)srow * DIN + col) = acc[0];
            if (col >= DATT && col < 3 * DATT) {
                const int isv = col >= 2 * DATT ? 1 : 0, cc = col - (isv ? 2 * DATT : DATT), g = cc >> 8, L = 128 << (2 * g);
                const size_t ob = (g == 0 ? O_KV0S : (g == 1 ? O_KV1S : O_KV2S)) + ((size_t)srow * L + (L - 1)) * 512 + isv * 256 + (cc & 255);
                *(f32x4*)(out + ob) = acc[0];
            }
        }
        pg8::Gemm g{XN, WIN, MP, DIN, D}; pg8::StaticOrder S; S.init(MP, DIN, G, bx); pg8::EpiProj E{QKV, UB, VBB, SA, SB, out};
        RUN_GEMM(pg8::EpiProj, g, S, E);
        if (BOTH(6)) GRID_BAR();
    }

    if (IN(7)) {
        LANE_VARS();
        attn_prompt_phase(lds + RING_OFF, QKV, AG, LSE, vcu, G, tidv, wave, lane);
        gmlp_phase(lds + RING_OFF, VBB, UB, WSP, b_sp, v_ln_g, v_ln_b, AG, out, vcu, G, wave, lane);
        for (int u = vcu; u < DB; u += G) sample_unit(lds, PROJS, cache0, cache1, cache2, w_sp, b_sp, v_ln_g, v_ln_b, AG, out, u, tidv, wave, lane);
        if (BOTH(7)) GRID_BAR();
    }

    if (IN(8)) {
        LANE_VARS();
        for (size_t i = gt; i < (size_t)MP * 96; i += NT) {
            const size_t t = i / 96; const int ch = (int)(i - t * 96), head = ch >> 3, hh = head & 3, g = head >> 2;
            const float l0 = LSE[t * 12 + hh], l1 = LSE[t * 12 + 4 + hh], l2 = LSE[t * 12 + 8 + hh], m = fmaxf(l0, fmaxf(l1, l2));
            const float e0 = __expf(l0 - m), e1 = __expf(l1 - m), e2 = __expf(l2 - m);
            const float w = (g == 0 ? e0 : (g == 1 ? e1 : e2)) / (e0 + e1 + e2);
            u32x4* p = (u32x4*)(AG + t * KAG + ch * 8); const u32x4 v = *p;
            u32x4 o; o.x = cvt_pk_bf16(bflo(v.x) * w, bfhi(v.x) * w); o.y = cvt_pk_bf16(bflo(v.y) * w, bfhi(v.y) * w); o.z = cvt_pk_bf16(bflo(v.z) * w, bfhi(v.z) * w); o.w = cvt_pk_bf16(bflo(v.w) * w, bfhi(v.w) * w);
            *p = o;
        }
        if (BOTH(8)) GRID_BAR();
    }

    if (IN(9)) {
        LANE_VARS();
        for (int it = vcu; it < D / 16; it += G) {
            f32x4 a0[1], a1[1]; a0[0] = (f32x4){0.f, 0.f, 0.f, 0.f}; a1[0] = a0[0];
            const int srow = 16 * wave + fr, col = 16 * it + 4 * fq;
            const bf16_t* bp = WAB + (size_t)(16 * it + fr) * KAG + 8 * fq; const bf16_t* ap = AG + (size_t)(MP + srow) * KAG + 8 * fq;
            skinny_dot<1>(a0, ap, bp, bp, DATT / 32);
            skinny_dot<1>(a1, ap + DATT, bp + DATT, bp + DATT, DG / 32);
            const f32x4 ga = *(const f32x4*)(PROJS + (size_t)srow * DIN + 3328 + col), gb = *(const f32x4*)(PROJS + (size_t)srow * DIN + 4352 + col);
            u32x2 w; w.x = cvt_pk_bf16(sigmoidf_(ga[0]) * a0[0][0] + sigmoidf_(gb[0]) * a1[0][0], sigmoidf_(ga[1]) * a0[0][1] + sigmoidf_(gb[1]) * a1[0][1]);
            w.y = cvt_pk_bf16(sigmoidf_(ga[2]) * a0[0][2] + sigmoidf_(gb[2]) * a1[0][2], sigmoidf_(ga[3]) * a0[0][3] + sigmoidf_(gb[3]) * a1[0][3]);
            *(u32x2*)(MG + (size_t)(MP + srow) * D + col) = w;
        }
        pg8::Gemm g{AG, WAB, MP, D, KAG}; pg8::StaticOrder S; S.init(MP, D, G, bx); pg8::EpiMerge E{SA, SB, MG};
        RUN_GEMM(pg8::EpiMerge, g, S, E);
        if (BOTH(9)) GRID_BAR();
    }

    if (IN(10)) {
        LANE_VARS();
        for (int it = vcu; it < D / 16; it += G) {
            f32x4 acc[1]; acc[0] = (f32x4){0.f, 0.f, 0.f, 0.f};
            const int srow = 16 * wave + fr, col = 16 * it + 4 * fq;
            const bf16_t* bp = WO + (size_t)(16 * it + fr) * D + 8 * fq;
            skinny_dot<1>(acc, MG + (size_t)(MP + srow) * D + 8 * fq, bp, bp, D / 32);
            const f32x4 gv = *(const f32x4*)(MOD + (size_t)(NB + srow) * NADA + 5 * D + col);
            *(f32x4*)(XS + (size_t)srow * D + col) = *(const f32x4*)(XS + (size_t)srow * D + col) + gv * acc[0];
        }
        pg8::Gemm g{MG, WO, MP, D, D}; pg8::StaticOrder S; S.init(MP, D, G, bx); pg8::EpiResid E{YP, YP, MOD, 5, 1.0f};
        RUN_GEMM(pg8::EpiResid, g, S, E);
        if (BOTH(10)) GRID_BAR();
    }

    if (IN(11)) { LANE_VARS(); norm_mod_rows(YP, XS, norm_g + 2 * D, MOD, 2, XN, gw, NGW, lane); if (BOTH(11)) GRID_BAR(); }

    if (IN(12)) { LANE_VARS(); FFN_UP_PHASE(W2U); if (BOTH(12)) GRID_BAR(); }
    if (IN(13)) { LANE_VARS(); FFN_DOWN_PHASE(W2D, YP, XS, 8); if (BOTH(13)) GRID_BAR(); }

    if (IN(14)) { LANE_VARS(); final_norm_rows(YP, XS, out + O_YS, final_g, gw, NGW, lane); }
#undef IN
#undef BOTH
}

extern "C" void kernel_launch(void* const* d_in, const int* in_sizes, int n_in, void* d_out, int out_size, void* d_ws, size_t ws_size, hipStream_t stream) {
    static int grid = 0;
    if (grid == 0) {
        if (n_in != 23 || in_sizes[0] != MP * D || (size_t)out_size != O_END || ws_size < WS_END) {
            fprintf(stderr, "kernel_launch: unexpected shapes: n_in %d, in0 %d, out %d, ws %zu (need %zu); nothing launched\n", n_in, n_in > 0 ? in_sizes[0] : -1, out_size, ws_size, (size_t)WS_END); grid = -1; return; }
        int dev = 0, cus = 0, per_cu = 0;
        if (hipGetDevice(&dev) != hipSuccess || hipDeviceGetAttribute(&cus, hipDeviceAttributeMultiprocessorCount, dev) != hipSuccess) { fprintf(stderr, "kernel_launch: device query failed\n"); grid = -1; return; }
        if (hipFuncSetAttribute((const void*)fwd_kernel, hipFuncAttributeMaxDynamicSharedMemorySize, LDS_BYTES) != hipSuccess) { fprintf(stderr, "kernel_launch: hipFuncSetAttribute failed\n"); grid = -1; return; }
        if (hipOccupancyMaxActiveBlocksPerMultiprocessor(&per_cu, (const void*)fwd_kernel, NWAVES * 64, LDS_BYTES) != hipSuccess || per_cu < 1)
            fprintf(stderr, "kernel_launch: note: occupancy query reports %d workgroups per CU\n", per_cu);
        (void)hipGetLastError();
        grid = cus;
    }
    if (grid < 0) return;
    if (hipMemsetAsync((char*)d_ws + WS_CTL, 0, CTL_ZERO_BYTES, stream) != hipSuccess) { fprintf(stderr, "kernel_launch: hipMemsetAsync failed\n"); return; }
    Args a{};
    for (int i = 0; i < 23; ++i) a.in[i] = (const float*)d_in[i];
    a.out = (float*)d_out; a.ws = (unsigned char*)d_ws;
    for (int li = 0; li < N_LAUNCHES; ++li) {
        a.ph_lo = SEGS[2 * li]; a.ph_hi = SEGS[2 * li + 1]; a.li = li; a.pad = 0;
        hipLaunchKernelGGL(fwd_kernel, dim3(grid), dim3(NWAVES * 64), LDS_BYTES, stream, a);
        const hipError_t le = hipPeekAtLastError();
        if (le != hipSuccess) { fprintf(stderr, "kernel_launch: launch %d failed: %s\n", li, hipGetErrorName(le)); break; }
    }
}
```

Baseline: 4.240 ms.

## Fuse RMSNorm into residual GEMM epilogues and spread KV cache copy across phases

Drops the standalone norm+modulate phases before token-mix and the second FFN. The residual epilogue now writes an unnormalised modulated bf16 activation and atomically accumulates each row's sum of squares. The next projection's epilogue applies rsqrt(ss/D) and a precomputed shift@W bias, computed in a skinny pre-pass. The KV cache copy is also split into chunks interleaved with several GEMM phases, and some epilogue loads are batched, so two grid barriers and full re-reads of the activation go away. The cost is float atomics, an extra bias GEMM, and a change in where rounding happens, since normalisation now follows the bf16 matmul.

```diff
diff --git a/kernel.hip b/kernel.hip
--- a/kernel.hip
+++ b/kernel.hip
@@ -25,6 +25,35 @@
 constexpr size_t O_YP = 0, O_YS = 67108864, O_KV0P = 67239936, O_KV1P = 68288512, O_KV2P = 72482816, O_VRP = 89260032,
                  O_KV0S = 90308608, O_KV1S = 98697216, O_KV2S = 132251648, O_VRS = 266469376, O_END = 266534912;
 
+constexpr size_t MiB = 1u << 20;
+constexpr size_t WS_CTL = 0, CTL_ZERO_BYTES = 2 * MiB;
+constexpr size_t WS_RSS1 = 1 * MiB, WS_RSS2 = 1 * MiB + 512 * 1024;
+constexpr size_t WS_W1U = 2 * MiB, WS_W1D = 13 * MiB, WS_WIN = 19 * MiB, WS_WAB = 30 * MiB, WS_WO = 33 * MiB, WS_W2U = 35 * MiB, WS_W2D = 46 * MiB, WS_ADAW = 52 * MiB;
+constexpr size_t WS_AADA = 70 * MiB;
+constexpr size_t WS_NG = 70 * MiB + 512 * 1024;
+constexpr size_t WS_MOD = 71 * MiB;
+constexpr size_t WS_WSP = 77 * MiB;
+constexpr size_t WS_XS = 78 * MiB;
+constexpr size_t WS_PROJS = 79 * MiB;
+constexpr size_t WS_LSE = 82 * MiB;
+constexpr size_t WS_SH1 = 85 * MiB, WS_SH2 = 85 * MiB + 512 * 1024;
+constexpr size_t WS_BIAS1 = 86 * MiB, WS_BIAS2 = 90 * MiB;
+constexpr size_t WS_XN = 96 * MiB;
+constexpr size_t WS_H = 226 * MiB;
+constexpr size_t WS_QKV = 226 * MiB;
+constexpr size_t WS_U = 514 * MiB;
+constexpr size_t WS_VB = 580 * MiB;
+constexpr size_t WS_SA = 644 * MiB, WS_SB = 772 * MiB;
+constexpr size_t WS_AG = 900 * MiB;
+constexpr size_t WS_MG = 1062 * MiB;
+constexpr size_t WS_END = 1192 * MiB;
+static_assert(WS_W1U + (size_t)2 * FF * D * 2 <= WS_W1D && WS_W1D + (size_t)D * FF * 2 <= WS_WIN && WS_WIN + (size_t)DIN * D * 2 <= WS_WAB && WS_WAB + (size_t)D * KAG * 2 <= WS_WO && WS_WO + (size_t)D * D * 2 <= WS_W2U, "ws map 1");
+static_assert(WS_W2U + (size_t)2 * FF * D * 2 <= WS_W2D && WS_W2D + (size_t)D * FF * 2 <= WS_ADAW && WS_ADAW + (size_t)NADA * D * 2 <= WS_AADA && WS_MOD + (size_t)NMOD * NADA * 4 <= WS_WSP, "ws map 2");
+static_assert((size_t)MPAD * 4 <= 512 * 1024 && WS_BIAS1 + (size_t)NMOD * DIN * 4 <= WS_BIAS2 && WS_BIAS2 + (size_t)NMOD * 2 * FF * 4 <= WS_XN, "ws map 6");
+static_assert(WS_PROJS + (size_t)DB * DIN * 4 <= WS_LSE && WS_LSE + (size_t)MP * 12 * 4 <= WS_SH1 && WS_XN + (size_t)MPAD * D * 2 <= WS_H && WS_H + (size_t)MPAD * FF * 2 <= WS_VB, "ws map 3");
+static_assert(WS_QKV + (size_t)MP * 2304 * 2 <= WS_U && WS_U + (size_t)MP * DG * 2 <= WS_VB && WS_VB + (size_t)MP * DG * 2 <= WS_SA && WS_SA + (size_t)MP * D * 2 <= WS_SB && WS_SB + (size_t)MP * D * 2 <= WS_AG, "ws map 4");
+static_assert(WS_AG + (size_t)MPAD * KAG * 2 <= WS_MG && WS_MG + (size_t)MPAD * D * 2 <= WS_END, "ws map 5");
+
 __device__ __forceinline__ unsigned cvt_pk_bf16(float lo, float hi) { unsigned r; asm volatile("v_cvt_pk_bf16_f32 %0, %1, %2" : "=v"(r) : "v"(lo), "v"(hi)); return r; }
 __device__ __forceinline__ float bf2f(unsigned short b) { return __uint_as_float((unsigned)b << 16); }
 __device__ __forceinline__ float bflo(unsigned w) { return __uint_as_float(w << 16); }
@@ -58,16 +87,31 @@
 };
 
 
-struct EpiUp {
+template <bool DEF> struct EpiUp {
     static constexpr bool PERM = true, AFTER_DRAIN = false; static constexpr int MID_T = 0;
-    bf16_t* H;
+    unsigned char* ws;
     __device__ __forceinline__ void operator()(const f32x4 (&acc)[2][2][4][2], const Unit& u, int wr, int wc, int fr, int fq) const {
         const int row0 = u.pm * BM + wr * 64 + fr, col0 = u.pn * HALF + wc * 32 + 8 * fq;
+        bf16_t* const H = (bf16_t*)(ws + WS_H); const float* const rss = (const float*)(ws + WS_RSS2); const float* const bias = (const float*)(ws + WS_BIAS2);
+        f32x4 bv[2][2];
+        if (DEF) { const float* bp = bias + (size_t)(u.pm >> 4) * (2 * FF) + u.pn * BM + wc * 32 + 8 * fq;
+#pragma unroll
+            for (int bj = 0; bj < 2; ++bj)
+#pragma unroll
+                for (int n = 0; n < 2; ++n) bv[bj][n] = *(const f32x4*)(bp + bj * HALF + 4 * n); }
+        float rr[2][4];
+        if (DEF) {
+#pragma unroll
+            for (int ai = 0; ai < 2; ++ai)
+#pragma unroll
+                for (int m = 0; m < 4; ++m) rr[ai][m] = rss[row0 + ai * HALF + m * 16]; }
 #pragma unroll
         for (int ai = 0; ai < 2; ++ai)
 #pragma unroll
             for (int m = 0; m < 4; ++m) {
-                const f32x4 a0 = acc[ai][0][m][0], a1 = acc[ai][0][m][1], b0 = acc[ai][1][m][0], b1 = acc[ai][1][m][1];
+                f32x4 a0 = acc[ai][0][m][0], a1 = acc[ai][0][m][1], b0 = acc[ai][1][m][0], b1 = acc[ai][1][m][1];
+                if (DEF) { const float r = __builtin_amdgcn_rsqf(rr[ai][m] * (1.0f / D) + EPS);
+                    a0 = a0 * r + bv[0][0]; a1 = a1 * r + bv[0][1]; b0 = b0 * r + bv[1][0]; b1 = b1 * r + bv[1][1]; }
                 u32x4 w;
                 w.x = cvt_pk_bf16(siluf_(a0[0]) * b0[0], siluf_(a0[1]) * b0[1]); w.y = cvt_pk_bf16(siluf_(a0[2]) * b0[2], siluf_(a0[3]) * b0[3]);
                 w.z = cvt_pk_bf16(siluf_(a1[0]) * b1[0], siluf_(a1[1]) * b1[1]); w.w = cvt_pk_bf16(siluf_(a1[2]) * b1[2], siluf_(a1[3]) * b1[3]);
@@ -75,32 +119,62 @@
             }
     }
 };
-struct EpiResid {
-    static constexpr bool PERM = false, AFTER_DRAIN = false; static constexpr int MID_T = 0;
-    const float* base; float* out; const float* mod; int gate_idx; float gs;
+template <bool NORMOUT, int GATE_IDX, int GS2, int NIDX> struct EpiResid {
+    static constexpr bool PERM = true, AFTER_DRAIN = false; static constexpr int MID_T = 0;
+    const float* base; float* out; unsigned char* ws;
     __device__ __forceinline__ void operator()(const f32x4 (&acc)[2][2][4][2], const Unit& u, int wr, int wc, int fr, int fq) const {
-        const int row0 = u.pm * BM + wr * 64 + fr, col0 = u.pn * BM + wc * 32 + 4 * fq;
-        const float* gp = mod + (size_t)(u.pm >> 4) * NADA + gate_idx * D + col0;
-        f32x4 gv[2][2];
+        const float* const mod = (const float*)(ws + WS_MOD); bf16_t* const xn = (bf16_t*)(ws + WS_XN); const float* const gain = (const float*)(ws + WS_NG) + NIDX * D;
+        float* const rss = (float*)(ws + (NIDX == 1 ? WS_RSS1 : WS_RSS2)); constexpr int gate_idx = GATE_IDX, sc_idx = 3 * NIDX + 1; constexpr float gs = 0.5f * GS2;
+        const int row0 = u.pm * BM + wr * 64 + fr, col0 = u.pn * BM + wc * 32 + 8 * fq;
+        const float* mp = mod + (size_t)(u.pm >> 4) * NADA + col0;
+        f32x4 gv[2][2], cav[2][2];
 #pragma unroll
         for (int bj = 0; bj < 2; ++bj)
 #pragma unroll
-            for (int n = 0; n < 2; ++n) gv[bj][n] = *(const f32x4*)(gp + bj * HALF + n * 16) * gs;
-#pragma unroll
-        for (int ai = 0; ai < 2; ++ai)
-#pragma unroll
-            for (int m = 0; m < 4; ++m) { const size_t off = (size_t)(row0 + ai * HALF + m * 16) * D + col0;
-#pragma unroll
-                for (int bj = 0; bj < 2; ++bj)
-#pragma unroll
-                    for (int n = 0; n < 2; ++n) { const f32x4 bs = *(const f32x4*)(base + off + bj * HALF + n * 16); *(f32x4*)(out + off + bj * HALF + n * 16) = bs + gv[bj][n] * acc[ai][bj][m][n]; } }
+            for (int n = 0; n < 2; ++n) { gv[bj][n] = *(const f32x4*)(mp + gate_idx * D + bj * HALF + 4 * n) * gs;
+                if (NORMOUT) cav[bj][n] = *(const f32x4*)(gain + col0 + bj * HALF + 4 * n) * (*(const f32x4*)(mp + sc_idx * D + bj * HALF + 4 * n) + 1.0f); }
+#pragma unroll
+        for (int hq = 0; hq < 4; ++hq) {
+            const int ai = hq >> 1, m0 = (hq & 1) * 2;
+            f32x4 bs[2][2][2];
+#pragma unroll
+            for (int mm = 0; mm < 2; ++mm)
+#pragma unroll
+                for (int bj = 0; bj < 2; ++bj) { const size_t off = (size_t)(row0 + ai * HALF + (m0 + mm) * 16) * D + col0 + bj * HALF; bs[mm][bj][0] = *(const f32x4*)(base + off); bs[mm][bj][1] = *(const f32x4*)(base + off + 4); }
+#pragma unroll
+            for (int mm = 0; mm < 2; ++mm) { const int m = m0 + mm, row = row0 + ai * HALF + m * 16; const size_t off = (size_t)row * D + col0; float ss = 0.f;
+#pragma unroll
+                for (int bj = 0; bj < 2; ++bj) {
+                    const f32x4 o0 = bs[mm][bj][0] + gv[bj][0] * acc[ai][bj][m][0], o1 = bs[mm][bj][1] + gv[bj][1] * acc[ai][bj][m][1];
+                    *(f32x4*)(out + off + bj * HALF) = o0; *(f32x4*)(out + off + bj * HALF + 4) = o1;
+                    if (NORMOUT) { ss += (o0[0] * o0[0] + o0[1] * o0[1]) + (o0[2] * o0[2] + o0[3] * o0[3]) + (o1[0] * o1[0] + o1[1] * o1[1]) + (o1[2] * o1[2] + o1[3] * o1[3]);
+                        const f32x4 x0 = o0 * cav[bj][0], x1 = o1 * cav[bj][1];
+                        u32x4 w; w.x = cvt_pk_bf16(x0[0], x0[1]); w.y = cvt_pk_bf16(x0[2], x0[3]); w.z = cvt_pk_bf16(x1[0], x1[1]); w.w = cvt_pk_bf16(x1[2], x1[3]);
+                        *(u32x4*)(xn + off + bj * HALF) = w; } }
+                if (NORMOUT) { ss += __shfl_xor(ss, 16); ss += __shfl_xor(ss, 32); if (fq == 0) atomicAdd(rss + row, ss); } }
+        }
     }
 };
 struct EpiProj {
     static constexpr bool PERM = true, AFTER_DRAIN = false; static constexpr int MID_T = 0;
-    bf16_t *QKV, *U, *VB, *SA, *SB; float* out;
-    __device__ __forceinline__ void operator()(const f32x4 (&acc)[2][2][4][2], const Unit& u, int wr, int wc, int fr, int fq) const {
+    unsigned char* ws; float* out;
+    __device__ __forceinline__ void operator()(f32x4 (&acc)[2][2][4][2], const Unit& u, int wr, int wc, int fr, int fq) const {
         const int pn = u.pn, row0 = u.pm * BM + wr * 64 + fr, c8 = wc * 32 + 8 * fq;
+        bf16_t* const QKV = (bf16_t*)(ws + WS_QKV); bf16_t* const U = (bf16_t*)(ws + WS_U); bf16_t* const VB = (bf16_t*)(ws + WS_VB); bf16_t* const SA = (bf16_t*)(ws + WS_SA); bf16_t* const SB = (bf16_t*)(ws + WS_SB);
+        const float* const rss = (const float*)(ws + WS_RSS1); const float* const bias = (const float*)(ws + WS_BIAS1);
+        { const float* bp = bias + (size_t)(u.pm >> 4) * DIN + pn * BM + c8; f32x4 bv[2][2];
+#pragma unroll
+          for (int bj = 0; bj < 2; ++bj)
+#pragma unroll
+              for (int n = 0; n < 2; ++n) bv[bj][n] = *(const f32x4*)(bp + bj * HALF + 4 * n);
+#pragma unroll
+          for (int ai = 0; ai < 2; ++ai)
+#pragma unroll
+              for (int m = 0; m < 4; ++m) { const float r = __builtin_amdgcn_rsqf(rss[row0 + ai * HALF + m * 16] * (1.0f / D) + EPS);
+#pragma unroll
+                  for (int bj = 0; bj < 2; ++bj)
+#pragma unroll
+                      for (int n = 0; n < 2; ++n) acc[ai][bj][m][n] = acc[ai][bj][m][n] * r + bv[bj][n]; } }
         bf16_t* dst; int ld; bool sig = false;
         if (pn < 9) { dst = QKV + pn * BM; ld = 3 * DATT; }
         else if (pn < 11) { dst = U + (pn - 9) * BM; ld = DG; }
@@ -135,29 +209,44 @@
 };
 struct EpiMerge {
     static constexpr bool PERM = true, AFTER_DRAIN = false; static constexpr int MID_T = DATT / 64;
-    const bf16_t *SA, *SB; bf16_t* MG;
+    unsigned char* ws;
     __device__ __forceinline__ void mid(f32x4 (&acc)[2][2][4][2], const Unit& u, int wr, int wc, int fr, int fq) const {
+        const bf16_t* const SA = (const bf16_t*)(ws + WS_SA); const bf16_t* const SB = (const bf16_t*)(ws + WS_SB);
         int row0 = u.pm * BM + wr * 64 + fr; const int col0 = u.pn * BM + wc * 32 + 8 * fq;
         asm volatile("" : "+v"(row0));
 #pragma unroll
-        for (int ai = 0; ai < 2; ++ai)
-#pragma unroll
-            for (int m = 0; m < 4; ++m) { const size_t off = (size_t)(row0 + ai * HALF + m * 16) * D + col0;
-#pragma unroll
-                for (int bj = 0; bj < 2; ++bj) { const u32x4 a = *(const u32x4*)(SA + off + bj * HALF), b = *(const u32x4*)(SB + off + bj * HALF);
+        for (int ai = 0; ai < 2; ++ai) {
+            u32x4 av[4][2], bv[4][2];
+#pragma unroll
+            for (int m = 0; m < 4; ++m)
+#pragma unroll
+                for (int bj = 0; bj < 2; ++bj) { const size_t off = (size_t)(row0 + ai * HALF + m * 16) * D + col0 + bj * HALF; av[m][bj] = *(const u32x4*)(SA + off); bv[m][bj] = *(const u32x4*)(SB + off); }
+#pragma unroll
+            for (int m = 0; m < 4; ++m)
+#pragma unroll
+                for (int bj = 0; bj < 2; ++bj) { const u32x4 a = av[m][bj], b = bv[m][bj];
                     f32x4 r0, r1;
                     r0[0] = bflo(a.x) * fast_rcp(bflo(b.x)); r0[1] = bfhi(a.x) * fast_rcp(bfhi(b.x)); r0[2] = bflo(a.y) * fast_rcp(bflo(b.y)); r0[3] = bfhi(a.y) * fast_rcp(bfhi(b.y));
                     r1[0] = bflo(a.z) * fast_rcp(bflo(b.z)); r1[1] = bfhi(a.z) * fast_rcp(bfhi(b.z)); r1[2] = bflo(a.w) * fast_rcp(bflo(b.w)); r1[3] = bfhi(a.w) * fast_rcp(bfhi(b.w));
-                    acc[ai][bj][m][0] *= r0; acc[ai][bj][m][1] *= r1; } }
+                    acc[ai][bj][m][0] *= r0; acc[ai][bj][m][1] *= r1; }
+        }
     }
     __device__ __forceinline__ void operator()(const f32x4 (&acc)[2][2][4][2], const Unit& u, int wr, int wc, int fr, int fq) const {
+        const bf16_t* const SB = (const bf16_t*)(ws + WS_SB); bf16_t* const MG = (bf16_t*)(ws + WS_MG);
         const int row0 = u.pm * BM + wr * 64 + fr, col0 = u.pn * BM + wc * 32 + 8 * fq;
+        u32x4 bv[2][4][2];
 #pragma unroll
         for (int ai = 0; ai < 2; ++ai)
 #pragma unroll
+            for (int m = 0; m < 4; ++m)
+#pragma unroll
+                for (int bj = 0; bj < 2; ++bj) bv[ai][m][bj] = *(const u32x4*)(SB + (size_t)(row0 + ai * HALF + m * 16) * D + col0 + bj * HALF);
+#pragma unroll
+        for (int ai = 0; ai < 2; ++ai)
+#pragma unroll
             for (int m = 0; m < 4; ++m) { const size_t off = (size_t)(row0 + ai * HALF + m * 16) * D + col0;
 #pragma unroll
-                for (int bj = 0; bj < 2; ++bj) { const u32x4 b = *(const u32x4*)(SB + off + bj * HALF); const f32x4 v0 = acc[ai][bj][m][0], v1 = acc[ai][bj][m][1];
+                for (int bj = 0; bj < 2; ++bj) { const u32x4 b = bv[ai][m][bj]; const f32x4 v0 = acc[ai][bj][m][0], v1 = acc[ai][bj][m][1];
                     u32x4 w; w.x = cvt_pk_bf16(v0[0] * bflo(b.x), v0[1] * bfhi(b.x)); w.y = cvt_pk_bf16(v0[2] * bflo(b.y), v0[3] * bfhi(b.y));
                     w.z = cvt_pk_bf16(v1[0] * bflo(b.z), v1[1] * bfhi(b.z)); w.w = cvt_pk_bf16(v1[2] * bflo(b.w), v1[3] * bfhi(b.w));
                     *(u32x4*)(MG + off + bj * HALF) = w; } }
@@ -336,29 +425,6 @@
 constexpr int N_LAUNCHES = (int)(sizeof(SEGS) / sizeof(int)) / 2;
 static_assert(N_LAUNCHES >= 1 && N_LAUNCHES <= 16, "1..16 launch segments");
 
-constexpr size_t MiB = 1u << 20;
-constexpr size_t WS_CTL = 0, CTL_ZERO_BYTES = 1 * MiB;
-constexpr size_t WS_W1U = 2 * MiB, WS_W1D = 13 * MiB, WS_WIN = 19 * MiB, WS_WAB = 30 * MiB, WS_WO = 33 * MiB, WS_W2U = 35 * MiB, WS_W2D = 46 * MiB, WS_ADAW = 52 * MiB;
-constexpr size_t WS_AADA = 70 * MiB;
-constexpr size_t WS_MOD = 71 * MiB;
-constexpr size_t WS_WSP = 77 * MiB;
-constexpr size_t WS_XS = 78 * MiB;
-constexpr size_t WS_PROJS = 79 * MiB;
-constexpr size_t WS_LSE = 82 * MiB;
-constexpr size_t WS_XN = 96 * MiB;
-constexpr size_t WS_H = 226 * MiB;
-constexpr size_t WS_QKV = 226 * MiB;
-constexpr size_t WS_U = 514 * MiB;
-constexpr size_t WS_VB = 580 * MiB;
-constexpr size_t WS_SA = 644 * MiB, WS_SB = 772 * MiB;
-constexpr size_t WS_AG = 900 * MiB;
-constexpr size_t WS_MG = 1062 * MiB;
-constexpr size_t WS_END = 1192 * MiB;
-static_assert(WS_W1U + (size_t)2 * FF * D * 2 <= WS_W1D && WS_W1D + (size_t)D * FF * 2 <= WS_WIN && WS_WIN + (size_t)DIN * D * 2 <= WS_WAB && WS_WAB + (size_t)D * KAG * 2 <= WS_WO && WS_WO + (size_t)D * D * 2 <= WS_W2U, "ws map 1");
-static_assert(WS_W2U + (size_t)2 * FF * D * 2 <= WS_W2D && WS_W2D + (size_t)D * FF * 2 <= WS_ADAW && WS_ADAW + (size_t)NADA * D * 2 <= WS_AADA && WS_MOD + (size_t)NMOD * NADA * 4 <= WS_WSP, "ws map 2");
-static_assert(WS_PROJS + (size_t)DB * DIN * 4 <= WS_LSE && WS_LSE + (size_t)MP * 12 * 4 <= WS_XN && WS_XN + (size_t)MPAD * D * 2 <= WS_H && WS_H + (size_t)MPAD * FF * 2 <= WS_VB, "ws map 3");
-static_assert(WS_QKV + (size_t)MP * 2304 * 2 <= WS_U && WS_U + (size_t)MP * DG * 2 <= WS_VB && WS_VB + (size_t)MP * DG * 2 <= WS_SA && WS_SA + (size_t)MP * D * 2 <= WS_SB && WS_SB + (size_t)MP * D * 2 <= WS_AG, "ws map 4");
-static_assert(WS_AG + (size_t)MPAD * KAG * 2 <= WS_MG && WS_MG + (size_t)MPAD * D * 2 <= WS_END, "ws map 5");
 constexpr int CW_BAR = 4096;
 
 constexpr int RING_OFF = 0, RING_BYTES = 131072;
@@ -472,18 +538,34 @@
         *(u32x4*)(WT + (size_t)(rbase + n) * ldt + koff + k0 + 8 * c) = o; }
     LDS_WAIT(); asm volatile("" ::: "memory");
 }
-__device__ __forceinline__ void kv_copy(const float* cache, float* outp, int L, size_t gt, size_t NT) {
-    const size_t n4 = (size_t)DB * L * 128;
-    const f32x4* src = (const f32x4*)cache + 128; f32x4* dst = (f32x4*)outp;
-    for (size_t i = gt; i < n4; i += 4 * NT) {
-        f32x4 v[4]; bool ok[4];
-#pragma unroll
-        for (int j = 0; j < 4; ++j) { const size_t k = i + j * NT; ok[j] = k < n4 && (int)((k >> 7) % (size_t)L) != L - 1; if (ok[j]) v[j] = __builtin_nontemporal_load(src + k); }
-#pragma unroll
-        for (int j = 0; j < 4; ++j) { const size_t k = i + j * NT; if (ok[j]) __builtin_nontemporal_store(v[j], dst + k); }
-    }
-}
-
+struct KvCopy {
+    const float *c0, *c1, *c2; float* out;
+    static constexpr int NJ = 4, HR0 = DB * 128 * 2, HR1 = DB * 512 * 2, HR2 = DB * 2048 * 2, WC0 = HR0 / NJ, WC1 = HR1 / NJ, WC2 = HR2 / NJ, WCT = WC0 + WC1 + WC2;
+    __device__ __forceinline__ unsigned locate(int wck, int lane, const char*& src, char*& dst) const {
+        const float* c; size_t ob; int L;
+        if (wck < WC0) { c = c0; ob = O_KV0S; L = 128; } else if (wck < WC0 + WC1) { wck -= WC0; c = c1; ob = O_KV1S; L = 512; } else { wck -= WC0 + WC1; c = c2; ob = O_KV2S; L = 2048; }
+        const size_t off = (size_t)wck * (NJ * 1024) + lane * 16 + 2048;
+        src = (const char*)c + 2048 + off; dst = (char*)(out + ob) + off;
+        unsigned mask = 0u;
+#pragma unroll
+        for (int j = 0; j < NJ; ++j) { const int hr = wck * NJ + j; if (wck < WC2 && (((hr >> 1) & (L - 1)) != L - 1)) mask |= 1u << j; }
+        return mask;
+    }
+    __device__ __forceinline__ void run(int first, int j0, int j1, int wave, int lane) const {
+        for (int j = j0; j < j1; j += 2) {
+            const char *sa, *sb; char *da, *db;
+            const int wa = first + wave + 8 * j, wb = wa + 8; const bool hb = j + 1 < j1;
+            const unsigned ma = __builtin_amdgcn_readfirstlane(locate(wa, lane, sa, da)), mb = hb ? __builtin_amdgcn_readfirstlane(locate(wb, lane, sb, db)) : 0u;
+            f32x4 va[NJ], vb[NJ];
+#pragma unroll
+            for (int q = 0; q < NJ; ++q) { if (ma & (1u << q)) va[q] = __builtin_nontemporal_load((const f32x4*)(sa + (q * 1024 - 2048))); if (mb & (1u << q)) vb[q] = __builtin_nontemporal_load((const f32x4*)(sb + (q * 1024 - 2048))); }
+#pragma unroll
+            for (int q = 0; q < NJ; ++q) { if (ma & (1u << q)) __builtin_nontemporal_store(va[q], (f32x4*)(da + (q * 1024 - 2048))); if (mb & (1u << q)) __builtin_nontemporal_store(vb[q], (f32x4*)(db + (q * 1024 - 2048))); }
+        }
+    }
+};
+constexpr int KV_PER_PHASE = KvCopy::WCT / 4, KV_PER_CU = KV_PER_PHASE / 256, KV_PER_WAVE = KV_PER_CU / 8;
+static_assert(KV_PER_PHASE * 4 == KvCopy::WCT && KV_PER_CU * 256 == KV_PER_PHASE && KV_PER_WAVE * 8 == KV_PER_CU, "KV copy split");
 template <int NBF>
 __device__ __forceinline__ void skinny_dot(f32x4 (&acc)[NBF], const bf16_t* ap, const bf16_t* bp0, const bf16_t* bp1, int nsteps) {
     for (int s = 0; s < nsteps; s += 8) {
@@ -843,6 +925,12 @@
 #define AG WSB(WS_AG)
 #define MG WSB(WS_MG)
 #define YP (out + O_YP)
+#define SH1 WSB(WS_SH1)
+#define SH2 WSB(WS_SH2)
+#define BIAS1 WSF(WS_BIAS1)
+#define BIAS2 WSF(WS_BIAS2)
+#define RSS1 WSF(WS_RSS1)
+#define RSS2 WSF(WS_RSS2)
 #define LANE_VARS() int tidv = threadIdx.x; asm volatile("" : "+v"(tidv)); const int lane = tidv & 63, fr = lane & 15, fq = lane >> 4; const size_t gt = (size_t)vcu * (NWAVES * 64) + tidv; (void)lane; (void)fr; (void)fq; (void)gt
 __global__ void __launch_bounds__(NWAVES * 64, 2) fwd_kernel(Args args) {
     extern __shared__ __attribute__((aligned(16))) unsigned char lds_raw[];
@@ -864,6 +952,11 @@
 #define IN(k) (lo <= (k) && (k) < hi)
 #define BOTH(k) (IN(k) && IN((k) + 1))
     float* const out = args.out;
+#define KV_BEFORE(KVQ) do { const KvCopy kc{cache0, cache1, cache2, out}; \
+        if (G == 256) kc.run((KVQ) * KV_PER_PHASE + vcu * KV_PER_CU, 0, (KV_PER_WAVE * (vcu & 3)) / 3, wave, lane); \
+        else for (int w0 = (KVQ) * KV_PER_PHASE + vcu * 8; w0 < ((KVQ) + 1) * KV_PER_PHASE; w0 += G * 8) kc.run(w0, 0, 1, wave, lane); } while (0)
+#define KV_AFTER(KVQ) do { const KvCopy kc{cache0, cache1, cache2, out}; \
+        if (G == 256) kc.run((KVQ) * KV_PER_PHASE + vcu * KV_PER_CU, (KV_PER_WAVE * (vcu & 3)) / 3, KV_PER_WAVE, wave, lane); } while (0)
 #if SIMPLE_GEMM
 #define RUN_GEMM(EPI, g, S, E) pg8::gemm_simple<EPI, pg8::StaticOrder>(g, S, E)
 #else
@@ -892,15 +985,13 @@
             u32x2 w; w.x = cvt_pk_bf16(siluf_(c[0]), siluf_(c[1])); w.y = cvt_pk_bf16(siluf_(c[2]), siluf_(c[3]));
             ((u32x2*)AADA)[i] = w;
         }
+        for (size_t i = gt; i < 3 * D / 4; i += NT) ((f32x4*)WSF(WS_NG))[i] = ((const f32x4*)norm_g)[i];
         for (size_t i = gt; i < (size_t)4 * 128 * 128 / 4; i += NT) {
             const int j0 = (int)(i & 31) * 4, rr = (int)(i >> 5) & 127;
             const f32x4 v = ((const f32x4*)w_sp)[i];
             u32x2 w; w.x = cvt_pk_bf16(j0 <= rr ? v[0] : 0.f, j0 + 1 <= rr ? v[1] : 0.f); w.y = cvt_pk_bf16(j0 + 2 <= rr ? v[2] : 0.f, j0 + 3 <= rr ? v[3] : 0.f);
             ((u32x2*)WSP)[i] = w;
         }
-        kv_copy(cache0, out + O_KV0S, 128, gt, NT);
-        kv_copy(cache1, out + O_KV1S, 512, gt, NT);
-        kv_copy(cache2, out + O_KV2S, 2048, gt, NT);
         if (BOTH(0)) GRID_BAR();
     }
 
@@ -912,38 +1003,63 @@
                 const bf16_t* bp = ADAW + (size_t)(16 * it + fr) * D + 8 * fq;
                 skinny_dot<1>(acc, AADA + (size_t)(16 * rb + fr) * D + 8 * fq, bp, bp, D / 32);
                 const int col = 16 * it + 4 * fq;
-                *(f32x4*)(MOD + (size_t)(16 * rb + fr) * NADA + col) = acc[0] + *(const f32x4*)(ada_b + col);
+                const f32x4 mv = acc[0] + *(const f32x4*)(ada_b + col); *(f32x4*)(MOD + (size_t)(16 * rb + fr) * NADA + col) = mv;
+                if ((col >= 3 * D && col < 4 * D) || (col >= 6 * D && col < 7 * D)) {
+                    u32x2 w; w.x = cvt_pk_bf16(mv[0], mv[1]); w.y = cvt_pk_bf16(mv[2], mv[3]);
+                    *(u32x2*)((col < 4 * D ? SH1 : SH2) + (size_t)(16 * rb + fr) * D + (col & (D - 1))) = w; }
             }
         if (BOTH(1)) GRID_BAR();
     }
 
-    if (IN(2)) { LANE_VARS(); norm_mod_rows(x_prompt, x_sample, norm_g, MOD, 0, XN, gw, NGW, lane); if (BOTH(2)) GRID_BAR(); }
-
-#define FFN_UP_PHASE(WU) do { \
+    if (IN(2)) {
+        LANE_VARS();
+        for (int it = vcu; it < (DIN + 2 * FF) / 16; it += G) {
+            const bool two = it >= DIN / 16; const int nb = two ? it - DIN / 16 : it, ncol = two ? 2 * FF : DIN;
+            const bf16_t* wt = two ? W2U : WIN; const bf16_t* sh = two ? SH2 : SH1; float* bo = two ? BIAS2 : BIAS1;
+            for (int rb = wave; rb < NMOD / 16; rb += NWAVES) {
+                f32x4 acc[1]; acc[0] = (f32x4){0.f, 0.f, 0.f, 0.f};
+                const bf16_t* bp = wt + (size_t)(16 * nb + fr) * D + 8 * fq;
+                skinny_dot<1>(acc, sh + (size_t)(16 * rb + fr) * D + 8 * fq, bp, bp, D / 32);
+                *(f32x4*)(bo + (size_t)(16 * rb + fr) * ncol + 16 * nb + 4 * fq) = acc[0];
+            }
+        }
+        norm_mod_rows(x_prompt, x_sample, norm_g, MOD, 0, XN, gw, NGW, lane);
+        if (BOTH(2)) GRID_BAR();
+    }
+
+#define FFN_UP_PHASE(WU, DEFN) do { \
         for (int it = vcu; it < FF / 16; it += G) {                                      \
-            const int j0 = 16 * it, ra = 256 * (j0 >> 7) + (j0 & 127) + fr; \
+            const int j0 = 16 * it, ra0 = 256 * (j0 >> 7) + (j0 & 127), ra = ra0 + fr, srow = 16 * wave + fr; \
             f32x4 acc[2]; acc[0] = (f32x4){0.f, 0.f, 0.f, 0.f}; acc[1] = acc[0]; \
-            const size_t row = (size_t)MP + 16 * wave + fr; \
+            const size_t row = (size_t)MP + srow; \
             skinny_dot<2>(acc, XN + row * D + 8 * fq, (WU) + (size_t)ra * D + 8 * fq, (WU) + (size_t)(ra + 128) * D + 8 * fq, D / 32); \
+            if (DEFN) { const float r = __builtin_amdgcn_rsqf(RSS2[row] * (1.0f / D) + EPS); const float* bp = BIAS2 + (size_t)(NB + srow) * (2 * FF) + ra0 + 4 * fq; \
+                acc[0] = acc[0] * r + *(const f32x4*)bp; acc[1] = acc[1] * r + *(const f32x4*)(bp + 128); } \
             u32x2 w; w.x = cvt_pk_bf16(siluf_(acc[0][0]) * acc[1][0], siluf_(acc[0][1]) * acc[1][1]); w.y = cvt_pk_bf16(siluf_(acc[0][2]) * acc[1][2], siluf_(acc[0][3]) * acc[1][3]); \
             *(u32x2*)(HB + row * FF + j0 + 4 * fq) = w; } \
-        pg8::Gemm g{XN, (WU), MP, 2 * FF, D}; pg8::StaticOrder S; S.init(MP, 2 * FF, G, bx); pg8::EpiUp E{HB}; \
-        RUN_GEMM(pg8::EpiUp, g, S, E); } while (0)
-#define FFN_DOWN_PHASE(WD, BASEP, BASES, GIDX) do { \
+        pg8::Gemm g{XN, (WU), MP, 2 * FF, D}; pg8::StaticOrder S; S.init(MP, 2 * FF, G, bx); pg8::EpiUp<DEFN> E{ws}; \
+        RUN_GEMM(pg8::EpiUp<DEFN>, g, S, E); } while (0)
+#define SKINNY_RESID(BASES, GIDX, GS, NORMO, GAINP, SCIDX, RSSP) do { \
+            const f32x4 gv = *(const f32x4*)(MOD + (size_t)(NB + srow) * NADA + (GIDX) * D + col) * (GS); \
+            const f32x4 xv = *(const f32x4*)((BASES) + (size_t)srow * D + col) + gv * acc[0]; \
+            *(f32x4*)(XS + (size_t)srow * D + col) = xv; \
+            if (NORMO) { const f32x4 ca = *(const f32x4*)((GAINP) + col) * (*(const f32x4*)(MOD + (size_t)(NB + srow) * NADA + (SCIDX) * D + col) + 1.0f), xa = xv * ca; \
+                u32x2 w; w.x = cvt_pk_bf16(xa[0], xa[1]); w.y = cvt_pk_bf16(xa[2], xa[3]); *(u32x2*)(XN + (size_t)(MP + srow) * D + col) = w; \
+                float ss = (xv[0] * xv[0] + xv[1] * xv[1]) + (xv[2] * xv[2] + xv[3] * xv[3]); ss += __shfl_xor(ss, 16); ss += __shfl_xor(ss, 32); \
+                if (fq == 0) atomicAdd((RSSP) + MP + srow, ss); } } while (0)
+#define FFN_DOWN_PHASE(WD, BASEP, BASES, GIDX, NORMO, NIDX, GAINP, SCIDX, RSSP) do { \
         for (int it = vcu; it < D / 16; it += G) { \
             f32x4 acc[1]; acc[0] = (f32x4){0.f, 0.f, 0.f, 0.f}; \
             const int srow = 16 * wave + fr, col = 16 * it + 4 * fq; \
             const bf16_t* bp = (WD) + (size_t)(16 * it + fr) * FF + 8 * fq; \
             skinny_dot<1>(acc, HB + (size_t)(MP + srow) * FF + 8 * fq, bp, bp, FF / 32); \
-            const f32x4 gv = *(const f32x4*)(MOD + (size_t)(NB + srow) * NADA + (GIDX) * D + col) * 0.5f; \
-            *(f32x4*)(XS + (size_t)srow * D + col) = *(const f32x4*)((BASES) + (size_t)srow * D + col) + gv * acc[0]; } \
-        pg8::Gemm g{HB, (WD), MP, D, FF}; pg8::StaticOrder S; S.init(MP, D, G, bx); pg8::EpiResid E{(BASEP), YP, MOD, (GIDX), 0.5f}; \
-        RUN_GEMM(pg8::EpiResid, g, S, E); } while (0)
-
-    if (IN(3)) { LANE_VARS(); FFN_UP_PHASE(W1U); if (BOTH(3)) GRID_BAR(); }
-    if (IN(4)) { LANE_VARS(); FFN_DOWN_PHASE(W1D, x_prompt, x_sample, 2); if (BOTH(4)) GRID_BAR(); }
-
-    if (IN(5)) { LANE_VARS(); norm_mod_rows(YP, XS, norm_g + D, MOD, 1, XN, gw, NGW, lane); if (BOTH(5)) GRID_BAR(); }
+            SKINNY_RESID(BASES, GIDX, 0.5f, NORMO, GAINP, SCIDX, RSSP); } \
+        pg8::Gemm g{HB, (WD), MP, D, FF}; pg8::StaticOrder S; S.init(MP, D, G, bx); typedef pg8::EpiResid<NORMO, GIDX, 1, NIDX> EpiR; EpiR E{(BASEP), YP, ws}; \
+        RUN_GEMM(EpiR, g, S, E); } while (0)
+
+    if (IN(3)) { LANE_VARS(); FFN_UP_PHASE(W1U, false); if (BOTH(3)) GRID_BAR(); }
+    if (IN(4)) { LANE_VARS(); KV_BEFORE(0); FFN_DOWN_PHASE(W1D, x_prompt, x_sample, 2, true, 1, norm_g + D, 4, RSS1); KV_AFTER(0); if (BOTH(4)) GRID_BAR(); }
+
 
     if (IN(6)) {
         LANE_VARS();
@@ -952,6 +1068,7 @@
             const int srow = 16 * wave + fr, col = 16 * it + 4 * fq;
             const bf16_t* bp = WIN + (size_t)(16 * it + fr) * D + 8 * fq;
             skinny_dot<1>(acc, XN + (size_t)(MP + srow) * D + 8 * fq, bp, bp, D / 32);
+            acc[0] = acc[0] * __builtin_amdgcn_rsqf(RSS1[MP + srow] * (1.0f / D) + EPS) + *(const f32x4*)(BIAS1 + (size_t)(NB + srow) * DIN + col);
             *(f32x4*)(PROJS + (size_t)srow * DIN + col) = acc[0];
             if (col >= DATT && col < 3 * DATT) {
                 const int isv = col >= 2 * DATT ? 1 : 0, cc = col - (isv ? 2 * DATT : DATT), g = cc >> 8, L = 128 << (2 * g);
@@ -959,7 +1076,7 @@
                 *(f32x4*)(out + ob) = acc[0];
             }
         }
-        pg8::Gemm g{XN, WIN, MP, DIN, D}; pg8::StaticOrder S; S.init(MP, DIN, G, bx); pg8::EpiProj E{QKV, UB, VBB, SA, SB, out};
+        pg8::Gemm g{XN, WIN, MP, DIN, D}; pg8::StaticOrder S; S.init(MP, DIN, G, bx); pg8::EpiProj E{ws, out};
         RUN_GEMM(pg8::EpiProj, g, S, E);
         if (BOTH(6)) GRID_BAR();
     }
@@ -988,6 +1105,7 @@
 
     if (IN(9)) {
         LANE_VARS();
+        KV_BEFORE(1);
         for (int it = vcu; it < D / 16; it += G) {
             f32x4 a0[1], a1[1]; a0[0] = (f32x4){0.f, 0.f, 0.f, 0.f}; a1[0] = a0[0];
             const int srow = 16 * wave + fr, col = 16 * it + 4 * fq;
@@ -999,30 +1117,31 @@
             w.y = cvt_pk_bf16(sigmoidf_(ga[2]) * a0[0][2] + sigmoidf_(gb[2]) * a1[0][2], sigmoidf_(ga[3]) * a0[0][3] + sigmoidf_(gb[3]) * a1[0][3]);
             *(u32x2*)(MG + (size_t)(MP + srow) * D + col) = w;
         }
-        pg8::Gemm g{AG, WAB, MP, D, KAG}; pg8::StaticOrder S; S.init(MP, D, G, bx); pg8::EpiMerge E{SA, SB, MG};
+        pg8::Gemm g{AG, WAB, MP, D, KAG}; pg8::StaticOrder S; S.init(MP, D, G, bx); pg8::EpiMerge E{ws};
         RUN_GEMM(pg8::EpiMerge, g, S, E);
+        KV_AFTER(1);
         if (BOTH(9)) GRID_BAR();
     }
 
     if (IN(10)) {
         LANE_VARS();
+        KV_BEFORE(2);
         for (int it = vcu; it < D / 16; it += G) {
             f32x4 acc[1]; acc[0] = (f32x4){0.f, 0.f, 0.f, 0.f};
             const int srow = 16 * wave + fr, col = 16 * it + 4 * fq;
             const bf16_t* bp = WO + (size_t)(16 * it + fr) * D + 8 * fq;
             skinny_dot<1>(acc, MG + (size_t)(MP + srow) * D + 8 * fq, bp, bp, D / 32);
-            const f32x4 gv = *(const f32x4*)(MOD + (size_t)(NB + srow) * NADA + 5 * D + col);
-            *(f32x4*)(XS + (size_t)srow * D + col) = *(const f32x4*)(XS + (size_t)srow * D + col) + gv * acc[0];
-        }
-        pg8::Gemm g{MG, WO, MP, D, D}; pg8::StaticOrder S; S.init(MP, D, G, bx); pg8::EpiResid E{YP, YP, MOD, 5, 1.0f};
-        RUN_GEMM(pg8::EpiResid, g, S, E);
+            SKINNY_RESID(XS, 5, 1.0f, true, norm_g + 2 * D, 7, RSS2);
+        }
+        pg8::Gemm g{MG, WO, MP, D, D}; pg8::StaticOrder S; S.init(MP, D, G, bx); typedef pg8::EpiResid<true, 5, 2, 2> EpiR; EpiR E{YP, YP, ws};
+        RUN_GEMM(EpiR, g, S, E);
+        KV_AFTER(2);
         if (BOTH(10)) GRID_BAR();
     }
 
-    if (IN(11)) { LANE_VARS(); norm_mod_rows(YP, XS, norm_g + 2 * D, MOD, 2, XN, gw, NGW, lane); if (BOTH(11)) GRID_BAR(); }
-
-    if (IN(12)) { LANE_VARS(); FFN_UP_PHASE(W2U); if (BOTH(12)) GRID_BAR(); }
-    if (IN(13)) { LANE_VARS(); FFN_DOWN_PHASE(W2D, YP, XS, 8); if (BOTH(13)) GRID_BAR(); }
+
+    if (IN(12)) { LANE_VARS(); FFN_UP_PHASE(W2U, true); if (BOTH(12)) GRID_BAR(); }
+    if (IN(13)) { LANE_VARS(); KV_BEFORE(3); FFN_DOWN_PHASE(W2D, YP, XS, 8, false, 1, norm_g, 0, RSS1); KV_AFTER(3); if (BOTH(13)) GRID_BAR(); }
 
     if (IN(14)) { LANE_VARS(); final_norm_rows(YP, XS, out + O_YS, final_g, gw, NGW, lane); }
 #undef IN
```

After: 4.130 ms. 2.6% less time.
